# Optimization experiments

Measured on AMD Instinct MI355X. Metric: run time of the kernel, lower is better.

The kernel has to match this reference:

```python
"""Hybrid diffusion / flow-matching backbone layer over latent tokens with a context prefix.

Each layer (weights shared by context and latent tokens):
  1. half-step SwiGLU FFN (macaron #1), sandwich RMSNorm, adaLN shift/scale/gate, residual weight 1/2
  2. parallel token mixers on the same normalised, modulated input, with one combined input projection:
       A: bidirectional S5 diagonal complex state-space layer (groups of 16 channels -> 64-dim complex state),
          associative scan per direction, Re(C h) + D u, GELU, then a GLU up to D_MODEL
       B: bidirectional multi-scale retention (RetNet), chunkwise recurrent form, 2-D axial rotary on latent q/k,
          per-head RMS normalisation, swish output gate, projection to D_MODEL
     branches merged with per-channel sigmoid gates from the input, then one output projection;
     sandwich RMSNorm, adaLN gate, residual
  3. half-step SwiGLU FFN (macaron #2)
Context tokens are modulated by c_ctx and read only context; latent scans start from the final context state of
the same direction.

Inputs:  x (BATCH, SEQ, D_MODEL), c (BATCH, D_MODEL), ctx (BATCH, CTX_LEN, D_MODEL), c_ctx (D_MODEL,), weights.
Output:  latent stream (BATCH, SEQ, D_MODEL).
"""
import math
import jax, jax.numpy as jnp
from jax import lax
import numpy as np

D_MODEL = 2048
BATCH = 2
SEQ = 4096
DEPTH = 1

GRID_W = 64
CTX_LEN = 256
N_ADA = 9
D_FF = 5632
SSM_WIDTH = 1024
SSM_GROUP = 16
SSM_GROUPS = SSM_WIDTH // SSM_GROUP
SSM_STATE = 64
RET_HEADS = 8
RET_DK = 128
RET_DV = 256
RET_QK_WIDTH = RET_HEADS * RET_DK
RET_V_WIDTH = RET_HEADS * RET_DV
RET_CHUNK = 128
ROPE_BASE = 10000.0
NORM_EPS = 1e-6
MIX_SPLITS = (SSM_WIDTH, RET_QK_WIDTH, RET_QK_WIDTH, RET_V_WIDTH, RET_V_WIDTH, D_MODEL, D_MODEL)
MIX_IN_WIDTH = sum(MIX_SPLITS)


def rmsnorm(h, g):
    hf = h.astype(jnp.float32)
    hf = hf * lax.rsqrt(jnp.mean(hf * hf, axis=-1, keepdims=True) + NORM_EPS)
    return (hf * g.astype(jnp.float32)).astype(h.dtype)


def head_rmsnorm(o):
    of = o.astype(jnp.float32)
    return of * lax.rsqrt(jnp.mean(of * of, axis=-1, keepdims=True) + NORM_EPS)


def ada_pre(h, ada, i, g):
    return rmsnorm(h, g) * (1.0 + ada[:, :, 3 * i + 1]) + ada[:, :, 3 * i]


def ada_post(h, out, ada, i, g, res_w):
    return (h + res_w * ada[:, :, 3 * i + 2] * rmsnorm(out, g)).astype(h.dtype)


def swiglu(h, w_in, w_out):
    gt, up = jnp.split(h @ w_in, 2, axis=-1)
    return (jax.nn.silu(gt) * up) @ w_out


def _flip(t, axis, rev):
    return jnp.flip(t, axis=axis) if rev else t


def rope_1d(t, pos):
    half = t.shape[-1] // 2
    inv = ROPE_BASE ** (-jnp.arange(half, dtype=jnp.float32) / half)
    ang = pos.astype(jnp.float32)[:, None] * inv
    cos = jnp.cos(ang).astype(t.dtype)
    sin = jnp.sin(ang).astype(t.dtype)
    t1, t2 = t[..., :half], t[..., half:]
    return jnp.concatenate([t1 * cos - t2 * sin, t1 * sin + t2 * cos], axis=-1)


def rope_2d(t, row, col):
    half = t.shape[-1] // 2
    return jnp.concatenate([rope_1d(t[..., :half], row), rope_1d(t[..., half:], col)], axis=-1)


def split_heads(t, dh):
    b, l, _ = t.shape
    return t.reshape(b, l, -1, dh).transpose(0, 2, 1, 3)


def merge_heads(o):
    b, h, l, dh = o.shape
    return o.transpose(0, 2, 1, 3).reshape(b, l, h * dh)


def complex_affine_combine(e1, e2):
    a1r, a1i, b1r, b1i = e1
    a2r, a2i, b2r, b2i = e2
    ar = a2r * a1r - a2i * a1i
    ai = a2r * a1i + a2i * a1r
    br = a2r * b1r - a2i * b1i + b2r
    bi = a2r * b1i + a2i * b1r + b2i
    return ar, ai, br, bi


def s5_scan(u, lam_re, lam_im, log_step, b_re, b_im, c_re, c_im, h0_re, h0_im, with_output):
    """One S5 direction in forward time order.
    u: (B, L, G, SSM_GROUP) f32; lam: (G, P); log_step: (G,); b: (G, P, SSM_GROUP); c: (G, SSM_GROUP, P);
    h0: (B, G, P). Returns y (B, L, G, SSM_GROUP) or None, and final state (re, im) (B, G, P)."""
    f32 = jnp.float32
    lam_re, lam_im = lam_re.astype(f32), lam_im.astype(f32)
    b_re, b_im = b_re.astype(f32), b_im.astype(f32)
    step = jnp.exp(log_step.astype(f32))[:, None]
    mag = jnp.exp(lam_re * step)
    a_re, a_im = mag * jnp.cos(lam_im * step), mag * jnp.sin(lam_im * step)
    den = lam_re * lam_re + lam_im * lam_im
    num_re, num_im = a_re - 1.0, a_im
    k_re = (num_re * lam_re + num_im * lam_im) / den
    k_im = (num_im * lam_re - num_re * lam_im) / den
    bb_re = k_re[..., None] * b_re - k_im[..., None] * b_im
    bb_im = k_re[..., None] * b_im + k_im[..., None] * b_re
    x_re = jnp.einsum('blgc,gpc->lbgp', u, bb_re)
    x_im = jnp.einsum('blgc,gpc->lbgp', u, bb_im)
    x_re = x_re.at[0].add(a_re * h0_re - a_im * h0_im)
    x_im = x_im.at[0].add(a_re * h0_im + a_im * h0_re)
    seq_len = u.shape[1]
    ar = jnp.broadcast_to(a_re, (seq_len, 1) + a_re.shape)
    ai = jnp.broadcast_to(a_im, (seq_len, 1) + a_im.shape)
    _, _, h_re, h_im = lax.associative_scan(complex_affine_combine, (ar, ai, x_re, x_im), axis=0)
    final = (h_re[-1], h_im[-1])
    if not with_output:
        return None, final
    y = (jnp.einsum('lbgp,gcp->blgc', h_re, c_re.astype(f32))
         - jnp.einsum('lbgp,gcp->blgc', h_im, c_im.astype(f32)))
    return y, final


def retention_chunked(q, k, v, log_gamma, s0, strict, with_output):
    """Retention in forward time order, chunkwise recurrent form.
    o_i = q_i (gamma^(i+1) S_in + sum_{j<=i (or j<i if strict)} gamma^(i-j) k_j^T v_j).
    q, k: (B, H, L, dk); v: (B, H, L, dv); log_gamma: (H,) f32; s0: (B, H, dk, dv) f32.
    Returns o (B, H, L, dv) or None, and the final state (B, H, dk, dv)."""
    b, h, seq_len, dk = k.shape
    dv = v.shape[-1]
    n = seq_len // RET_CHUNK
    kc = k.reshape(b, h, n, RET_CHUNK, dk)
    vc = v.reshape(b, h, n, RET_CHUNK, dv)
    pos = jnp.arange(RET_CHUNK, dtype=jnp.float32)
    lg = log_gamma[:, None]
    w_end = jnp.exp(lg * (RET_CHUNK - 1.0 - pos))
    kv = jnp.einsum('bhncd,bhnce->nbhde', kc * w_end[None, :, None, :, None], vc)
    g_chunk = jnp.exp(log_gamma * RET_CHUNK)[None, :, None, None]

    def step(s, inc):
        return g_chunk * s + inc, s

    s_final, s_in = lax.scan(step, s0, kv)
    if not with_output:
        return None, s_final
    qc = q.reshape(b, h, n, RET_CHUNK, dk)
    diff = pos[:, None] - pos[None, :]
    mask = diff > 0 if strict else diff >= 0
    decay = jnp.where(mask, jnp.exp(lg[:, :, None] * jnp.where(mask, diff, 0.0)), 0.0)
    scores = jnp.einsum('bhnid,bhnjd->bhnij', qc, kc) * decay[None, :, None]
    o = jnp.einsum('bhnij,bhnje->bhnie', scores, vc)
    w_in = jnp.exp(lg * (pos + 1.0))
    o = o + jnp.einsum('bhnid,nbhde->bhnie', qc * w_in[None, :, None, :, None], s_in)
    return o.reshape(b, h, seq_len, dv), s_final


def merge_branches(y_ssm, o_ret, g, gs, gr, ssm_glu_w, ret_w_proj, mix_w_out):
    a = jax.nn.gelu(y_ssm)
    ga, gb = jnp.split(a @ ssm_glu_w, 2, axis=-1)
    ssm_branch = ga * jax.nn.sigmoid(gb)
    ret_branch = (jax.nn.silu(g) * o_ret) @ ret_w_proj
    merged = jax.nn.sigmoid(gs) * ssm_branch + jax.nn.sigmoid(gr) * ret_branch
    return merged @ mix_w_out


def token_mixer(u_x, u_c, w_in, lam_re, lam_im, log_step, b_re, b_im, c_re, c_im, d_skip,
                glu_w, decay_logit, ret_w_proj, w_out, with_ctx_out):
    f32 = jnp.float32
    b, seq_len, _ = u_x.shape
    ctx_len = u_c.shape[1]
    dt = u_x.dtype
    rows = seq_len // GRID_W
    row = jnp.repeat(jnp.arange(rows, dtype=jnp.int32), GRID_W)
    col = jnp.tile(jnp.arange(GRID_W, dtype=jnp.int32), rows)
    cuts = [int(v) for v in np.cumsum(MIX_SPLITS)[:-1]]
    s_x, q_x, k_x, v_x, g_x, gs_x, gr_x = jnp.split(u_x @ w_in, cuts, axis=-1)
    s_c, q_c, k_c, v_c, g_c, gs_c, gr_c = jnp.split(u_c @ w_in, cuts, axis=-1)

    us_x = s_x.astype(f32).reshape(b, seq_len, SSM_GROUPS, SSM_GROUP)
    us_c = s_c.astype(f32).reshape(b, ctx_len, SSM_GROUPS, SSM_GROUP)
    dg = d_skip.astype(f32).reshape(SSM_GROUPS, SSM_GROUP)
    y_x = dg * us_x
    y_c = dg * us_c
    h_zero = jnp.zeros((b, SSM_GROUPS, SSM_STATE), f32)
    for d in range(2):
        rev = d == 1
        prm = (lam_re[d], lam_im[d], log_step[d], b_re[d], b_im[d], c_re[d], c_im[d])
        yc_d, (hc_re, hc_im) = s5_scan(_flip(us_c, 1, rev), *prm, h_zero, h_zero, with_ctx_out)
        yx_d, _ = s5_scan(_flip(us_x, 1, rev), *prm, hc_re, hc_im, True)
        y_x = y_x + _flip(yx_d, 1, rev)
        if with_ctx_out:
            y_c = y_c + _flip(yc_d, 1, rev)

    q_scale = RET_DK ** -0.5
    qx = rope_2d(split_heads(q_x, RET_DK), row, col) * q_scale
    kx = rope_2d(split_heads(k_x, RET_DK), row, col)
    vx = split_heads(v_x, RET_DV)
    qc = split_heads(q_c, RET_DK) * q_scale
    kc = split_heads(k_c, RET_DK)
    vc = split_heads(v_c, RET_DV)
    log_gamma = jax.nn.log_sigmoid(decay_logit.astype(f32))
    s_zero = jnp.zeros((b, RET_HEADS, RET_DK, RET_DV), f32)
    ox_dirs = []
    oc_dirs = []
    for d in range(2):
        rev = d == 1
        oc_d, s_ctx = retention_chunked(_flip(qc, 2, rev), _flip(kc, 2, rev), _flip(vc, 2, rev),
                                        log_gamma[d], s_zero, rev, with_ctx_out)
        ox_d, _ = retention_chunked(_flip(qx, 2, rev), _flip(kx, 2, rev), _flip(vx, 2, rev),
                                    log_gamma[d], s_ctx, rev, True)
        ox_dirs.append(_flip(ox_d, 2, rev))
        if with_ctx_out:
            oc_dirs.append(_flip(oc_d, 2, rev))
    o_x = merge_heads(head_rmsnorm(ox_dirs[0] + ox_dirs[1])).astype(dt)

    out_x = merge_branches(y_x.reshape(b, seq_len, SSM_WIDTH).astype(dt), o_x, g_x, gs_x, gr_x,
                           glu_w, ret_w_proj, w_out)
    if not with_ctx_out:
        return out_x, None
    o_c = merge_heads(head_rmsnorm(oc_dirs[0] + oc_dirs[1])).astype(dt)
    out_c = merge_branches(y_c.reshape(b, ctx_len, SSM_WIDTH).astype(dt), o_c, g_c, gs_c, gr_c,
                           glu_w, ret_w_proj, w_out)
    return out_x, out_c


def setup_inputs(seed: int = 0) -> dict:
    key = jax.random.key(seed)
    ks = jax.random.split(key, 24)
    f32 = jnp.float32
    G, P, H = SSM_GROUPS, SSM_STATE, RET_HEADS

    def normal(k, shape, scale):
        return jax.random.normal(k, shape, f32) * scale

    n_idx = jnp.arange(P, dtype=f32)
    heads = jnp.arange(H, dtype=f32)
    decay_base = jnp.log(2.0 ** (5.0 + heads) - 1.0)
    return {
        "x": normal(ks[0], (BATCH, SEQ, D_MODEL), 1.0),
        "c": normal(ks[1], (BATCH, D_MODEL), 1.0),
        "ctx": normal(ks[2], (BATCH, CTX_LEN, D_MODEL), 1.0),
        "c_ctx": normal(ks[3], (D_MODEL,), 1.0),
        "ada_w": normal(ks[4], (DEPTH, D_MODEL, N_ADA * D_MODEL), 0.5 * D_MODEL ** -0.5),
        "ada_b": normal(ks[5], (DEPTH, N_ADA * D_MODEL), 0.02),
        "norm_g": 1.0 + normal(ks[6], (DEPTH, 6, D_MODEL), 0.02),
        "ffn_w_in": normal(ks[7], (DEPTH, 2, D_MODEL, 2 * D_FF), D_MODEL ** -0.5),
        "ffn_w_out": normal(ks[8], (DEPTH, 2, D_FF, D_MODEL), D_FF ** -0.5),
        "mix_w_in": normal(ks[9], (DEPTH, D_MODEL, MIX_IN_WIDTH), D_MODEL ** -0.5),
        "ssm_lam_re": -0.5 + normal(ks[10], (DEPTH, 2, G, P), 0.01),
        "ssm_lam_im": math.pi * n_idx + normal(ks[11], (DEPTH, 2, G, P), 0.01),
        "ssm_log_step": jax.random.uniform(ks[12], (DEPTH, 2, G), f32, math.log(1e-3), math.log(1e-1)),
        "ssm_b_re": normal(ks[13], (DEPTH, 2, G, P, SSM_GROUP), (2 * SSM_GROUP) ** -0.5),
        "ssm_b_im": normal(ks[14], (DEPTH, 2, G, P, SSM_GROUP), (2 * SSM_GROUP) ** -0.5),
        "ssm_c_re": normal(ks[15], (DEPTH, 2, G, SSM_GROUP, P), P ** -0.5),
        "ssm_c_im": normal(ks[16], (DEPTH, 2, G, SSM_GROUP, P), P ** -0.5),
        "ssm_d": normal(ks[17], (DEPTH, SSM_WIDTH), 1.0),
        "ssm_glu_w": normal(ks[18], (DEPTH, SSM_WIDTH, 2 * D_MODEL), SSM_WIDTH ** -0.5),
        "ret_decay_logit": decay_base + normal(ks[19], (DEPTH, 2, H), 0.05),
        "ret_w_proj": normal(ks[20], (DEPTH, RET_V_WIDTH, D_MODEL), RET_V_WIDTH ** -0.5),
        "mix_w_out": normal(ks[21], (DEPTH, D_MODEL, D_MODEL), D_MODEL ** -0.5),
    }


def reference(x, c, ctx, c_ctx, ada_w, ada_b, norm_g, ffn_w_in, ffn_w_out, mix_w_in,
              ssm_lam_re, ssm_lam_im, ssm_log_step, ssm_b_re, ssm_b_im, ssm_c_re, ssm_c_im,
              ssm_d, ssm_glu_w, ret_decay_logit, ret_w_proj, mix_w_out):
    b = x.shape[0]
    for l in range(DEPTH):
        last = l == DEPTH - 1
        g = norm_g[l]
        ada_x = (jax.nn.silu(c) @ ada_w[l] + ada_b[l]).reshape(b, 1, N_ADA, D_MODEL)
        ada_c = (jax.nn.silu(c_ctx) @ ada_w[l] + ada_b[l]).reshape(1, 1, N_ADA, D_MODEL)

        x = ada_post(x, swiglu(ada_pre(x, ada_x, 0, g[0]), ffn_w_in[l, 0], ffn_w_out[l, 0]), ada_x, 0, g[1], 0.5)
        ctx = ada_post(ctx, swiglu(ada_pre(ctx, ada_c, 0, g[0]), ffn_w_in[l, 0], ffn_w_out[l, 0]), ada_c, 0, g[1], 0.5)

        u_x = ada_pre(x, ada_x, 1, g[2])
        u_c = ada_pre(ctx, ada_c, 1, g[2])
        mix_x, mix_c = token_mixer(u_x, u_c, mix_w_in[l], ssm_lam_re[l], ssm_lam_im[l], ssm_log_step[l],
                                   ssm_b_re[l], ssm_b_im[l], ssm_c_re[l], ssm_c_im[l], ssm_d[l],
                                   ssm_glu_w[l], ret_decay_logit[l], ret_w_proj[l], mix_w_out[l],
                                   not last)
        x = ada_post(x, mix_x, ada_x, 1, g[3], 1.0)

        x = ada_post(x, swiglu(ada_pre(x, ada_x, 2, g[4]), ffn_w_in[l, 1], ffn_w_out[l, 1]), ada_x, 2, g[5], 0.5)
        if not last:
            ctx = ada_post(ctx, mix_c, ada_c, 1, g[3], 1.0)
            ctx = ada_post(ctx, swiglu(ada_pre(ctx, ada_c, 2, g[4]), ffn_w_in[l, 1], ffn_w_out[l, 1]), ada_c, 2, g[5], 0.5)
    return x
```

## Files before the change

kernel.hip:

```cpp
#include <hip/hip_runtime.h>
#include <cstdio>
#include <cstdint>

#define GAS __attribute__((address_space(1)))
#define LAS __attribute__((address_space(3)))
typedef unsigned short bf16;
typedef unsigned v4u __attribute__((ext_vector_type(4)));
typedef unsigned v2u __attribute__((ext_vector_type(2)));
typedef float f32x4 __attribute__((ext_vector_type(4)));
typedef float f32x2 __attribute__((ext_vector_type(2)));
typedef short bf16x8 __attribute__((ext_vector_type(8)));
typedef short bf16x4 __attribute__((ext_vector_type(4)));

constexpr int D = 2048, NB = 2, SEQ = 4096, MX = NB * SEQ, LC = 256, MC = NB * LC, MT = MX + MC;
constexpr int DFF = 5632, NFF = 2 * DFF, SW = 1024, NMIX = 11264, NH = 8, DK = 128, DV = 256, CH = 128, NCH = SEQ / CH;
constexpr int NADA = 9 * D;
constexpr float EPS = 1e-6f;
constexpr int NWAVES = 8;

constexpr size_t MiB = 1u << 20;
constexpr size_t WS_CTL = 0, CTL_ZERO_BYTES = 1 * MiB;
constexpr size_t WS_W1T = 1 * MiB, WS_W2T = 45 * MiB, WS_WMT = 67 * MiB, WS_WGT = 115 * MiB, WS_WPT = 123 * MiB, WS_WOT = 131 * MiB, WS_W3T = 139 * MiB, WS_W4T = 183 * MiB;
constexpr size_t WS_ABUF = 205 * MiB;
constexpr size_t WS_HBUF = 239 * MiB;
constexpr size_t WS_OBUF = 335 * MiB;
constexpr size_t WS_US = 403 * MiB;
constexpr size_t WS_Q = 420 * MiB, WS_QF = 436 * MiB, WS_QB = 452 * MiB;
constexpr size_t WS_K = 468 * MiB;
constexpr size_t WS_KFT = 484 * MiB, WS_KBT = 500 * MiB, WS_KFTC = 516 * MiB, WS_KBTC = 517 * MiB;
constexpr size_t WS_STREAM = WS_KFT;
constexpr size_t WS_VT = 518 * MiB, WS_VTC = 550 * MiB;
constexpr size_t WS_YF = 552 * MiB;
constexpr size_t WS_S5WE = WS_YF, WS_S5WY1 = WS_YF + 8 * MiB, WS_S5WY2 = WS_YF + 16 * MiB, WS_S5KT = WS_YF + 24 * MiB, WS_S5BRF = WS_YF + 26 * MiB, WS_S5APOW = WS_YF + 28 * MiB;
constexpr size_t WS_S5E = WS_ABUF, WS_S5ZH = WS_ABUF + 17 * MiB;
constexpr int S5_ROWS = 272;
constexpr size_t WS_AGLU = 584 * MiB;
constexpr size_t WS_TAB = 600 * MiB;
constexpr size_t WS_END = 602 * MiB;
constexpr size_t TAB_ROPE = 0, TAB_LG2 = 16384, TAB_AR = 32768, TAB_AI = 65536, TAB_END = 131072;
constexpr size_t TAB_MODV = 262144;
constexpr int CW_BAR = 4096;
constexpr size_t CTL_ADA = 65536;

#define RLX_AGENT __ATOMIC_RELAXED, __HIP_MEMORY_SCOPE_AGENT
#define LDS_WAIT() asm volatile("s_waitcnt lgkmcnt(0)" ::: "memory")
#define VM_WAIT() asm volatile("s_waitcnt vmcnt(0)" ::: "memory")

__device__ __forceinline__ unsigned f2bf(float f) { unsigned u = __builtin_bit_cast(unsigned, f); return (u + 0x7fffu + ((u >> 16) & 1u)) >> 16; }
__device__ __forceinline__ unsigned pk2(float lo, float hi) { return f2bf(lo) | (f2bf(hi) << 16); }
__device__ __forceinline__ unsigned cvt_pk_bf16(float lo, float hi) { unsigned r; asm volatile("v_cvt_pk_bf16_f32 %0, %1, %2" : "=v"(r) : "v"(lo), "v"(hi)); return r; }
__device__ __forceinline__ float bflo(unsigned w) { return __builtin_bit_cast(float, w << 16); }
__device__ __forceinline__ float bfhi(unsigned w) { return __builtin_bit_cast(float, w & 0xffff0000u); }
__device__ __forceinline__ float fast_sigmoid(float x) { return __builtin_amdgcn_rcpf(1.0f + __builtin_amdgcn_exp2f(-1.4426950408889634f * x)); }
__device__ __forceinline__ float fast_silu(float x) { return x * fast_sigmoid(x); }
__device__ __forceinline__ float gelu_tanh(float x) { const float u = 0.7978845608028654f * (x + 0.044715f * x * x * x); return x * fast_sigmoid(2.0f * u); }
__device__ __forceinline__ int lane_id() { return (int)__builtin_amdgcn_mbcnt_hi(~0u, __builtin_amdgcn_mbcnt_lo(~0u, 0u)); }
__device__ __forceinline__ float shfl_xor_l(float v, int mask, int lane) { return __builtin_bit_cast(float, __builtin_amdgcn_ds_bpermute((lane ^ mask) << 2, __builtin_bit_cast(int, v))); }
__device__ __forceinline__ float wave_sum(float v, int lane) {
#pragma unroll
    for (int o = 1; o < 64; o <<= 1) v += shfl_xor_l(v, o, lane);
    return v;
}

#define XB_TMO      128
#define XB_XCNT(j)  (256  + 64 * (j))
#define XB_XSUB(j)  (1280 + 64 * (j))
#define XB_XGEN(j)  (2304 + 64 * (j))
#define XB_TOP      3328
#define XB_TOPGEN   3392
#define XCD_BAR_WORDS 3456
#define XB_SPIN_CAP (1u << 18)
__device__ __forceinline__ unsigned xb_ld(unsigned* p)              { return __hip_atomic_load(p, __ATOMIC_RELAXED, __HIP_MEMORY_SCOPE_AGENT); }
__device__ __forceinline__ unsigned xb_add(unsigned* p, unsigned v) { return __hip_atomic_fetch_add(p, v, __ATOMIC_RELAXED, __HIP_MEMORY_SCOPE_AGENT); }
__device__ __forceinline__ unsigned xb_xcc_id() { return (unsigned)__builtin_amdgcn_s_getreg((3 << 11) | 20) & 0xFu; }
#define XB_SPIN(cond, bar) do { unsigned _sp = 0; while (cond) { __builtin_amdgcn_s_sleep(1); \
    if ((++_sp & 255u) == 0u) { if (xb_ld(&(bar)[XB_TMO])) break; if (_sp > XB_SPIN_CAP) { atomicAdd(&(bar)[XB_TMO], 1u); break; } } } } while (0)
struct XcdBarrier { unsigned* bar; unsigned x; volatile LAS unsigned* st; };
__device__ __forceinline__ XcdBarrier xcd_barrier_post(unsigned* bar, volatile LAS unsigned* st) {
    XcdBarrier b; b.bar = bar; b.x = xb_xcc_id(); b.st = st;
    if (threadIdx.x == 0) (void)xb_add(&bar[XB_XCNT(b.x)], 1u);
    return b;
}
__device__ __forceinline__ void xcd_barrier_complete(unsigned* bar, unsigned x, unsigned& nloc, unsigned& nx) {
    const unsigned G = gridDim.x * gridDim.y * gridDim.z;
    unsigned sum, cnt, mine, sp = 0u;
    for (;;) {
        sum = 0u; cnt = 0u; mine = 0u;
#pragma unroll
        for (unsigned j = 0; j < 16; ++j) { const unsigned c = xb_ld(&bar[XB_XCNT(j)]); sum += c; cnt += (c > 0u) ? 1u : 0u; mine = (j == x) ? c : mine; }
        if (sum == G) break;
        __builtin_amdgcn_s_sleep(1);
        if ((++sp & 255u) == 0u) { if (xb_ld(&bar[XB_TMO])) break; if (sp > XB_SPIN_CAP) { atomicAdd(&bar[XB_TMO], 1u); break; } }
    }
    nloc = mine > 0u ? mine : 1u; nx = cnt > 0u ? cnt : 1u;
}
__device__ __forceinline__ void xcd_barrier(const XcdBarrier& b) {
    asm volatile("s_waitcnt vmcnt(0)" ::: "memory");
    __syncthreads();
    if (threadIdx.x == 0) {
        unsigned* bar = b.bar;
        __builtin_amdgcn_s_waitcnt(0);
        unsigned nloc = b.st[0], nx = b.st[1];
        if (nloc == 0u) { xcd_barrier_complete(bar, b.x, nloc, nx); b.st[0] = nloc; b.st[1] = nx; }
        const unsigned old = xb_add(&bar[XB_XSUB(b.x)], 1u);
        const unsigned gen = old / nloc;
        if (old + 1u == (gen + 1u) * nloc) {
            __builtin_amdgcn_fence(__ATOMIC_RELEASE, "agent");
            asm volatile("s_waitcnt vmcnt(0)" ::: "memory");
            const unsigned og = xb_add(&bar[XB_TOP], 1u);
            const unsigned tg = og / nx;
            if (og + 1u == (tg + 1u) * nx) xb_add(&bar[XB_TOPGEN], 1u);
            else XB_SPIN(xb_ld(&bar[XB_TOPGEN]) == tg, bar);
            __builtin_amdgcn_fence(__ATOMIC_ACQUIRE, "agent");
            xb_add(&bar[XB_XGEN(b.x)], 1u);
            asm volatile("s_waitcnt vmcnt(0)" ::: "memory");
        } else {
            XB_SPIN(xb_ld(&bar[XB_XGEN(b.x)]) == gen, bar);
            __builtin_amdgcn_fence(__ATOMIC_ACQUIRE, "agent");
            asm volatile("s_waitcnt vmcnt(0)" ::: "memory");
        }
    }
    __syncthreads();
}

namespace pg8 {
constexpr int BM = 256, BK = 64, HALF = 128, HTB = HALF * BK * 2, STAGE_BYTES = 8 * HTB, NXCD = 8;
__device__ __forceinline__ int lds_byte(int r, int c) { const int st = (r >> 4) * 2 + (c >> 5), rr = r & 15, cc = c & 31, ob = rr * 64 + cc * 2; return st * 1024 + (ob ^ (((ob >> 9) & 1) << 5)); }
__device__ __forceinline__ void stage_rc(int b, int& R, int& C) { const int st = b / 1024, sb = b % 1024, swz = sb ^ (((sb >> 9) & 1) << 5); R = (st >> 1) * 16 + swz / 64; C = (st & 1) * 32 + (swz % 64) / 2; }
__device__ __forceinline__ int perm32(int rho) { const int n = rho >> 4, i = rho & 15; return 8 * (i >> 2) + 4 * n + (i & 3); }

struct Unit {
    const char* A; const char* B; unsigned info;
    __device__ __forceinline__ int pm() const { return (int)(info & 255u); }
    __device__ __forceinline__ int pn() const { return (int)((info >> 8) & 255u); }
    __device__ __forceinline__ int kind() const { return (int)((info >> 16) & 15u); }
    __device__ __forceinline__ int nt() const { return (int)((info >> 20) & 255u); }
    __device__ __forceinline__ int cont() const { return (int)((info >> 28) & 1u); }
};
__device__ __forceinline__ Unit make_unit(const char* A, const char* B, int pm, int pn, int kind, int nt, int cont) { return Unit{A, B, (unsigned)pm | ((unsigned)pn << 8) | ((unsigned)kind << 16) | ((unsigned)nt << 20) | ((unsigned)cont << 28)}; }
__device__ __forceinline__ int xcd_remap(int L, int nwg) { const int q = nwg / NXCD, r = nwg % NXCD, xcd = L % NXCD, off = L / NXCD; return (xcd < r ? xcd * (q + 1) : r * (q + 1) + (xcd - r) * q) + off; }

template <class Epi, class Sched>
__device__ __forceinline__ void gemm_phase(LAS unsigned char* lds, const int K, const Sched& S, const Epi& E, const int wave_) {
    int tid = wave_ * 64 + lane_id(); asm volatile("" : "+v"(tid));
    const int wid = wave_, lane = tid & 63, wr = wid >> 2, wc = wid & 3, fr = lane & 15, fq = lane >> 4;
    unsigned voffA[2], voffB[2];
#pragma unroll
    for (int i = 0; i < 2; ++i) { int R, C; stage_rc(tid * 16 + i * 8192, R, C); const int Rb = (R & ~31) + perm32(R & 31);
        voffA[i] = (unsigned)(R * K + C) * 2u; voffB[i] = (unsigned)(Rb * K + C) * 2u; }
    const size_t kstep = (size_t)(BK * 2);
    const size_t hstep = (size_t)HALF * K * 2;
    const unsigned ldsw = (unsigned)wid * 1024u;
    const int aoff = lds_byte(wr * 64 + fr, fq * 8), boff = lds_byte(wc * 32 + fr, fq * 8);
#define PG8_SA(b, h) (((b) * 2 + (h)) * HTB)
#define PG8_SB(b, h) ((4 + (b) * 2 + (h)) * HTB)
#define PG8_STAGE(bufoff, gbase, voff) do { _Pragma("unroll") for (int _i = 0; _i < 2; ++_i) \
        __builtin_amdgcn_global_load_lds((const unsigned*)((const char*)(gbase) + (voff)[_i]), (LAS unsigned*)(lds + (bufoff) + ldsw + _i * 8192), 16, 0, 0); } while (0)
#define PG8_LDA(dst, b, h) do { _Pragma("unroll") for (int m = 0; m < 4; ++m) _Pragma("unroll") for (int k = 0; k < 2; ++k) dst[m][k] = *(const LAS bf16x8*)(lds + PG8_SA(b, h) + aoff + m * 2048 + k * 1024); } while (0)
#define PG8_LDB(dst, b, h) do { _Pragma("unroll") for (int n = 0; n < 2; ++n) _Pragma("unroll") for (int k = 0; k < 2; ++k) dst[n][k] = *(const LAS bf16x8*)(lds + PG8_SB(b, h) + boff + n * 2048 + k * 1024); } while (0)
#define PG8_MMA(ai, bj, At, Bt) do { __builtin_amdgcn_s_setprio(1); _Pragma("unroll") for (int m = 0; m < 4; ++m) _Pragma("unroll") for (int n = 0; n < 2; ++n) _Pragma("unroll") for (int k = 0; k < 2; ++k) \
        acc[ai][bj][m][n] = __builtin_amdgcn_mfma_f32_16x16x32_bf16(Bt[n][k], At[m][k], acc[ai][bj][m][n], 0, 0, 0); __builtin_amdgcn_s_setprio(0); } while (0)
#define PG8_WAIT_V(n) asm volatile("s_waitcnt vmcnt(" #n ")" ::: "memory")
#define PG8_WAIT_L(n) asm volatile("s_waitcnt lgkmcnt(" #n ")" ::: "memory")
#define PG8_BAR __builtin_amdgcn_s_barrier()
#define PG8_SCHED __builtin_amdgcn_sched_barrier(0)
    Unit cur, nxt; int ui = 0;
    if (!S.next(0, cur)) return;
    f32x4 acc[2][2][4][2];
#pragma unroll
    for (int a = 0; a < 2; ++a)
#pragma unroll
        for (int b = 0; b < 2; ++b)
#pragma unroll
            for (int m = 0; m < 4; ++m)
#pragma unroll
                for (int n = 0; n < 2; ++n) acc[a][b][m][n] = (f32x4){0.f, 0.f, 0.f, 0.f};
    bf16x8 At[4][2], B0[2][2], B1[2][2];
    const char* cA = cur.A; const char* cB = cur.B;
    PG8_STAGE(PG8_SB(0, 0), cB, voffB); PG8_STAGE(PG8_SB(0, 1), cB + hstep, voffB); PG8_STAGE(PG8_SA(0, 0), cA, voffA); PG8_STAGE(PG8_SA(0, 1), cA + hstep, voffA);
    if (wr == 1) PG8_BAR;
    PG8_WAIT_V(2); PG8_BAR;
    PG8_STAGE(PG8_SB(1, 0), cB + kstep, voffB); PG8_STAGE(PG8_SA(1, 0), cA + kstep, voffA); PG8_STAGE(PG8_SB(1, 1), cB + hstep + kstep, voffB);
    PG8_WAIT_V(6); PG8_BAR;
    for (;;) {
        const bool has_next = S.next(ui + 1, nxt);
        const char* nA = has_next ? nxt.A : cA; const char* nB = has_next ? nxt.B : cB;
        const int nt = cur.nt();
        for (int t = 0; t < nt; t += 2) {
            const bool last = (t == nt - 2);
            const char* a1 = cA + (size_t)(t + 1) * kstep;
            const char* a2 = last ? nA : cA + (size_t)(t + 2) * kstep; const char* b2 = last ? nB : cB + (size_t)(t + 2) * kstep;
            const char* a3 = a2 + kstep; const char* b3 = b2 + kstep;
            PG8_LDB(B0, 0, 0); PG8_LDB(B1, 0, 1); PG8_SCHED; PG8_LDA(At, 0, 0); PG8_STAGE(PG8_SA(1, 1), a1 + hstep, voffA);
            PG8_WAIT_V(8); PG8_WAIT_L(0); PG8_BAR; PG8_MMA(0, 0, At, B0); PG8_MMA(0, 1, At, B1); PG8_BAR; PG8_SCHED;
            PG8_LDA(At, 0, 1); PG8_STAGE(PG8_SB(0, 0), b2, voffB); PG8_STAGE(PG8_SB(0, 1), b2 + hstep, voffB); PG8_STAGE(PG8_SA(0, 0), a2, voffA);
            PG8_WAIT_V(8); PG8_WAIT_L(0); PG8_BAR; PG8_MMA(1, 0, At, B0); PG8_MMA(1, 1, At, B1); PG8_BAR; PG8_SCHED;
            PG8_LDB(B0, 1, 0); PG8_LDB(B1, 1, 1); PG8_SCHED; PG8_LDA(At, 1, 0); PG8_STAGE(PG8_SA(0, 1), a2 + hstep, voffA);
            PG8_WAIT_V(8); PG8_WAIT_L(0); PG8_BAR; PG8_MMA(0, 0, At, B0); PG8_MMA(0, 1, At, B1); PG8_BAR; PG8_SCHED;
            PG8_LDA(At, 1, 1); PG8_STAGE(PG8_SB(1, 0), b3, voffB); PG8_STAGE(PG8_SB(1, 1), b3 + hstep, voffB); PG8_STAGE(PG8_SA(1, 0), a3, voffA);
            PG8_WAIT_V(8); PG8_WAIT_L(0); PG8_BAR; PG8_MMA(1, 0, At, B0); PG8_MMA(1, 1, At, B1); PG8_BAR; PG8_SCHED;
        }
        if (wr == 0) PG8_BAR;
        if (!cur.cont()) E(acc, cur, wr, wc, fr, fq);
        if (!has_next) break;
        if (!cur.cont()) {
#pragma unroll
        for (int a = 0; a < 2; ++a)
#pragma unroll
            for (int b = 0; b < 2; ++b)
#pragma unroll
                for (int m = 0; m < 4; ++m)
#pragma unroll
                    for (int n = 0; n < 2; ++n) acc[a][b][m][n] = (f32x4){0.f, 0.f, 0.f, 0.f};
        }
        cur = nxt; cA = nA; cB = nB; ++ui;
        if (wr == 1) PG8_BAR;
    }
    PG8_WAIT_V(0);
    PG8_BAR;
#undef PG8_SA
#undef PG8_SB
#undef PG8_STAGE
#undef PG8_LDA
#undef PG8_LDB
#undef PG8_MMA
#undef PG8_WAIT_V
#undef PG8_WAIT_L
#undef PG8_BAR
#undef PG8_SCHED
}

struct GridOrder {
    const char* A; const char* B; size_t tstep; int nM, nN, nwg, G, c, nt;
    __device__ __forceinline__ void init(const void* A_, const void* B_, int K, int nM_, int nN_, int G_, int c_) { A = (const char*)A_; B = (const char*)B_; tstep = (size_t)BM * K * 2; nM = nM_; nN = nN_; nwg = nM * nN; G = G_; c = c_; nt = K / BK; }
    __device__ __forceinline__ bool next(int i, Unit& u) const {
        const long L = (long)i * G + c; if (L >= nwg) return false;
        int wgid;
        if ((nwg & 63) == 0 && (nM & 7) == 0) {
            const int q = nwg >> 3, xcd = (int)L & 7, off = (int)L >> 3, blk = off >> 6;
            int o2 = off;
            if (blk < (q >> 6)) { const int rem = off & 63, half = rem >> 5, j = rem & 31; o2 = (blk << 6) + ((j >> 2) << 3) + half * 4 + (j & 3); }
            wgid = xcd * q + o2;
        } else wgid = xcd_remap((int)L, nwg);
        const int nig = 8 * nN, gid = wgid / nig, fm = gid * 8, gsz = (nM - fm) < 8 ? (nM - fm) : 8;
        const int pm = fm + ((wgid % nig) % gsz), pn = (wgid % nig) / gsz;
        u = make_unit(A + (size_t)pm * tstep, B + (size_t)pn * tstep, pm, pn, 0, nt, 0); return true;
    }
};
}

typedef f32x4 Acc[2][2][4][2];
struct EpiSwiGLU {
    bf16* Hid;
    __device__ __forceinline__ void operator()(const Acc& acc, const pg8::Unit& u, int wr, int wc, int fr0, int fq0) const {
        int fr = fr0, fq = fq0; asm volatile("" : "+v"(fr), "+v"(fq));
        const int row0 = u.pm() * 256 + wr * 64 + fr, col0 = u.pn() * 128 + wc * 32 + 8 * fq;
#pragma unroll
        for (int ai = 0; ai < 2; ++ai)
#pragma unroll
            for (int m = 0; m < 4; ++m) {
                float v[8];
#pragma unroll
                for (int n = 0; n < 2; ++n)
#pragma unroll
                    for (int j = 0; j < 4; ++j) v[4 * n + j] = fast_silu(acc[ai][0][m][n][j]) * acc[ai][1][m][n][j];
                v4u w; w.x = cvt_pk_bf16(v[0], v[1]); w.y = cvt_pk_bf16(v[2], v[3]); w.z = cvt_pk_bf16(v[4], v[5]); w.w = cvt_pk_bf16(v[6], v[7]);
                *(v4u*)(Hid + (size_t)(row0 + ai * 128 + m * 16) * DFF + col0) = w;
            }
    }
};
struct EpiO16 {
    bf16* C; int ldc;
    __device__ __forceinline__ void operator()(const Acc& acc, const pg8::Unit& u, int wr, int wc, int fr0, int fq0) const {
        int fr = fr0, fq = fq0; asm volatile("" : "+v"(fr), "+v"(fq));
        const int row0 = u.pm() * 256 + wr * 64 + fr, col0 = u.pn() * 256 + wc * 32 + 8 * fq;
#pragma unroll
        for (int ai = 0; ai < 2; ++ai)
#pragma unroll
            for (int m = 0; m < 4; ++m) { bf16* rowp = C + (size_t)(row0 + ai * 128 + m * 16) * ldc + col0;
#pragma unroll
                for (int bj = 0; bj < 2; ++bj) { const f32x4 a = acc[ai][bj][m][0], b = acc[ai][bj][m][1];
                    v4u w; w.x = cvt_pk_bf16(a[0], a[1]); w.y = cvt_pk_bf16(a[2], a[3]); w.z = cvt_pk_bf16(b[0], b[1]); w.w = cvt_pk_bf16(b[2], b[3]);
                    *(v4u*)(rowp + bj * 128) = w; } }
    }
};
struct EpiGLU {
    const bf16* SGS; bf16* out;
    __device__ __forceinline__ void operator()(const Acc& acc, const pg8::Unit& u, int wr, int wc, int fr0, int fq0) const {
        int fr = fr0, fq = fq0; asm volatile("" : "+v"(fr), "+v"(fq));
        const int row0 = u.pm() * 256 + wr * 64 + fr, col0 = u.pn() * 128 + wc * 32 + 8 * fq;
#pragma unroll
        for (int ai = 0; ai < 2; ++ai)
#pragma unroll
            for (int m = 0; m < 4; ++m) {
                const size_t off = (size_t)(row0 + ai * 128 + m * 16) * D + col0;
                const v4u s = *(const v4u*)(SGS + off);
                const float sg[8] = {bflo(s.x), bfhi(s.x), bflo(s.y), bfhi(s.y), bflo(s.z), bfhi(s.z), bflo(s.w), bfhi(s.w)};
                float v[8];
#pragma unroll
                for (int n = 0; n < 2; ++n)
#pragma unroll
                    for (int j = 0; j < 4; ++j) v[4 * n + j] = acc[ai][0][m][n][j] * fast_sigmoid(acc[ai][1][m][n][j]) * sg[4 * n + j];
                v4u w; w.x = cvt_pk_bf16(v[0], v[1]); w.y = cvt_pk_bf16(v[2], v[3]); w.z = cvt_pk_bf16(v[4], v[5]); w.w = cvt_pk_bf16(v[6], v[7]);
                *(v4u*)(out + off) = w;
            }
    }
};
struct EpiMerge {
    const bf16* SGR; bf16* mg;
    __device__ __forceinline__ void operator()(const Acc& acc, const pg8::Unit& u, int wr, int wc, int fr0, int fq0) const {
        int fr = fr0, fq = fq0; asm volatile("" : "+v"(fr), "+v"(fq));
        const int row0 = u.pm() * 256 + wr * 64 + fr, col0 = u.pn() * 256 + wc * 32 + 8 * fq;
#pragma unroll
        for (int ai = 0; ai < 2; ++ai)
#pragma unroll
            for (int m = 0; m < 4; ++m)
#pragma unroll
                for (int bj = 0; bj < 2; ++bj) {
                    const size_t off = (size_t)(row0 + ai * 128 + m * 16) * D + col0 + bj * 128;
                    const v4u s = *(const v4u*)(SGR + off), p = *(const v4u*)(mg + off);
                    const float sg[8] = {bflo(s.x), bfhi(s.x), bflo(s.y), bfhi(s.y), bflo(s.z), bfhi(s.z), bflo(s.w), bfhi(s.w)};
                    const float pp[8] = {bflo(p.x), bfhi(p.x), bflo(p.y), bfhi(p.y), bflo(p.z), bfhi(p.z), bflo(p.w), bfhi(p.w)};
                    float v[8];
#pragma unroll
                    for (int n = 0; n < 2; ++n)
#pragma unroll
                        for (int j = 0; j < 4; ++j) v[4 * n + j] = pp[4 * n + j] + sg[4 * n + j] * acc[ai][bj][m][n][j];
                    v4u w; w.x = cvt_pk_bf16(v[0], v[1]); w.y = cvt_pk_bf16(v[2], v[3]); w.z = cvt_pk_bf16(v[4], v[5]); w.w = cvt_pk_bf16(v[6], v[7]);
                    *(v4u*)(mg + off) = w;
                }
    }
};

constexpr int CTX_SPLIT = 4;
constexpr size_t WS_SLAB = WS_Q;
struct Ffn1DownOrder {
    const char* A; const char* B; int G, c;
    static constexpr int NBIG = (MX / 256) * (D / 256), NSMALL = (MC / 256) * (D / 256) * CTX_SPLIT;
    __device__ __forceinline__ bool next(int i, pg8::Unit& u) const {
        const long L = (long)i * G + c; if (L >= NBIG + NSMALL) return false;
        const size_t tstep = (size_t)256 * DFF * 2;
        int pm, pn, kind, nt; size_t koff;
        if (L < NBIG) { const int w = pg8::xcd_remap((int)L, NBIG); const int nig = 8 * 8, gid = w / nig, r = w % nig; pm = gid * 8 + (r & 7); pn = r >> 3; kind = 0; nt = DFF / 64; koff = 0; }
        else { const int w = (int)L - NBIG, sp = w & 3, t = w >> 2; pm = 32 + (t & 1); pn = t >> 1; kind = 1 + sp; nt = DFF / 64 / CTX_SPLIT; koff = (size_t)sp * (DFF / CTX_SPLIT) * 2; }
        u = pg8::make_unit(A + (size_t)pm * tstep + koff, B + (size_t)pn * tstep + koff, pm, pn, kind, nt, 0); return true;
    }
};
struct EpiFfn1Down {
    bf16* O; float* slab;
    __device__ __forceinline__ void operator()(const Acc& acc, const pg8::Unit& u, int wr, int wc, int fr0, int fq0) const {
        int fr = fr0, fq = fq0; asm volatile("" : "+v"(fr), "+v"(fq));
        const int row0 = u.pm() * 256 + wr * 64 + fr, col0 = u.pn() * 256 + wc * 32 + 8 * fq;
        if (u.kind() == 0) {
#pragma unroll
            for (int ai = 0; ai < 2; ++ai)
#pragma unroll
                for (int m = 0; m < 4; ++m) { bf16* rowp = O + (size_t)(row0 + ai * 128 + m * 16) * D + col0;
#pragma unroll
                    for (int bj = 0; bj < 2; ++bj) { const f32x4 a = acc[ai][bj][m][0], b = acc[ai][bj][m][1];
                        v4u w; w.x = cvt_pk_bf16(a[0], a[1]); w.y = cvt_pk_bf16(a[2], a[3]); w.z = cvt_pk_bf16(b[0], b[1]); w.w = cvt_pk_bf16(b[2], b[3]);
                        *(v4u*)(rowp + bj * 128) = w; } }
        } else {
            float* C = slab + (size_t)(u.kind() - 1) * MC * D - (size_t)MX * D;
#pragma unroll
            for (int ai = 0; ai < 2; ++ai)
#pragma unroll
                for (int m = 0; m < 4; ++m) { float* rowp = C + (size_t)(row0 + ai * 128 + m * 16) * D + col0;
#pragma unroll
                    for (int bj = 0; bj < 2; ++bj) { *(f32x4*)(rowp + bj * 128) = acc[ai][bj][m][0]; *(f32x4*)(rowp + bj * 128 + 4) = acc[ai][bj][m][1]; } }
        }
    }
};

enum { MK_S = 0, MK_Q = 1, MK_K = 2, MK_G = 3, MK_GS = 4, MK_GR = 5, MK_KT = 6, MK_VT = 7 };
struct EpiMix {
    unsigned char* ws;
    __device__ __forceinline__ void operator()(const Acc& acc, const pg8::Unit& u, int wr, int wc, int fr0, int fq0) const {
        int fr = fr0, fq = fq0; asm volatile("" : "+v"(fr), "+v"(fq));
        bf16* const US = (bf16*)(ws + WS_US); bf16* const Q = (bf16*)(ws + WS_Q); bf16* const KN = (bf16*)(ws + WS_K);
        bf16* const SG = (bf16*)(ws + WS_HBUF); bf16* const SGS = (bf16*)(ws + WS_HBUF + 32 * MiB); bf16* const SGR = (bf16*)(ws + WS_HBUF + 64 * MiB);
        bf16* const KFTC = (bf16*)(ws + WS_KFTC);
        bf16* const VT = (bf16*)(ws + WS_VT); bf16* const VTC = (bf16*)(ws + WS_VTC);
        const f32x2* const rope = (const f32x2*)(ws + WS_TAB + TAB_ROPE);
        const float* const lg2 = (const float*)(ws + WS_TAB + TAB_LG2);
        const int kind = u.kind();
        if (kind == MK_S) {
#pragma unroll
            for (int ai = 0; ai < 2; ++ai)
#pragma unroll
                for (int m = 0; m < 4; ++m) {
                    const int row = u.pm() * 256 + ai * 128 + wr * 64 + m * 16 + fr;
                    int b_, crow;
                    if (row < MX) { b_ = row >> 12; crow = (row & (SEQ - 1)) >> 4; } else { b_ = (row - MX) >> 8; crow = 256 + (((row - MX) & (LC - 1)) >> 4); }
                    const int s = row & 15;
#pragma unroll
                    for (int bj = 0; bj < 2; ++bj) {
                        const int ch = u.pn() * 256 + bj * 128 + wc * 32 + 8 * fq, g = ch >> 4, c0 = ch & 15;
                        const f32x4 a = acc[ai][bj][m][0], b = acc[ai][bj][m][1];
                        v4u w; w.x = cvt_pk_bf16(a[0], a[1]); w.y = cvt_pk_bf16(a[2], a[3]); w.z = cvt_pk_bf16(b[0], b[1]); w.w = cvt_pk_bf16(b[2], b[3]);
                        *(v4u*)(US + ((size_t)((b_ * 64 + g) * S5_ROWS + crow)) * 256 + s * 16 + c0) = w;
                    }
                }
        } else if (kind == MK_G || kind == MK_GS || kind == MK_GR) {
            bf16* dst = kind == MK_G ? SG : (kind == MK_GS ? SGS : SGR);
            const int row0 = u.pm() * 256 + wr * 64 + fr, col0 = u.pn() * 256 + wc * 32 + 8 * fq;
#pragma unroll
            for (int ai = 0; ai < 2; ++ai)
#pragma unroll
                for (int m = 0; m < 4; ++m)
#pragma unroll
                    for (int bj = 0; bj < 2; ++bj) {
                        float v[8];
#pragma unroll
                        for (int n = 0; n < 2; ++n)
#pragma unroll
                            for (int j = 0; j < 4; ++j) { const float x = acc[ai][bj][m][n][j]; const float s = fast_sigmoid(x); v[4 * n + j] = kind == MK_G ? x * s : s; }
                        v4u w; w.x = cvt_pk_bf16(v[0], v[1]); w.y = cvt_pk_bf16(v[2], v[3]); w.z = cvt_pk_bf16(v[4], v[5]); w.w = cvt_pk_bf16(v[6], v[7]);
                        *(v4u*)(dst + (size_t)(row0 + ai * 128 + m * 16) * D + col0 + bj * 128) = w;
                    }
        } else if (kind == MK_Q || kind == MK_K) {
            const int p = wc >> 1, i0 = 16 * (wc & 1) + 4 * fq;
            const int d0 = 64 * p + i0;
            const bool isctx = u.pm() >= 32;
            f32x4 cs0[8], cs1[8];
#pragma unroll
            for (int am = 0; am < 8; ++am) {
                const int row = u.pm() * 256 + (am >> 2) * 128 + wr * 64 + (am & 3) * 16 + fr;
                const int l = row & (SEQ - 1), pos = p ? (l & 63) : (l >> 6);
                if (!isctx) { cs0[am] = *(const f32x4*)(rope + pos * 32 + i0); cs1[am] = *(const f32x4*)(rope + pos * 32 + i0 + 2); }
                else { cs0[am] = (f32x4){1.f, 0.f, 1.f, 0.f}; cs1[am] = cs0[am]; }
            }
#pragma unroll
            for (int ai = 0; ai < 2; ++ai)
#pragma unroll
                for (int m = 0; m < 4; ++m) {
                    const int am = ai * 4 + m;
                    const int row = u.pm() * 256 + ai * 128 + wr * 64 + m * 16 + fr;
                    const float cc[4] = {cs0[am][0], cs0[am][2], cs1[am][0], cs1[am][2]}, ss[4] = {cs0[am][1], cs0[am][3], cs1[am][1], cs1[am][3]};
#pragma unroll
                    for (int bj = 0; bj < 2; ++bj) {
                        const int head = 2 * u.pn() + bj;
                        float y1[4], y2[4];
#pragma unroll
                        for (int j = 0; j < 4; ++j) { const float x1 = acc[ai][bj][m][0][j], x2 = acc[ai][bj][m][1][j]; y1[j] = x1 * cc[j] - x2 * ss[j]; y2[j] = x1 * ss[j] + x2 * cc[j]; }
                        const int cpos = 32 * wc + 8 * fq;
                        v4u w;
                        if (kind == MK_K) {
                            w.x = cvt_pk_bf16(y1[0], y1[1]); w.y = cvt_pk_bf16(y1[2], y1[3]); w.z = cvt_pk_bf16(y2[0], y2[1]); w.w = cvt_pk_bf16(y2[2], y2[3]);
                            if (!isctx) *(v4u*)(KN + (size_t)row * 1024 + head * 128 + cpos) = w;
                            else *(v4u*)(KFTC + (size_t)(row - MX) * 1024 + head * 128 + cpos) = w;
                        } else {
                            const float qs = 0.08838834764831845f;
                            w.x = cvt_pk_bf16(y1[0] * qs, y1[1] * qs); w.y = cvt_pk_bf16(y1[2] * qs, y1[3] * qs); w.z = cvt_pk_bf16(y2[0] * qs, y2[1] * qs); w.w = cvt_pk_bf16(y2[2] * qs, y2[3] * qs);
                            *(v4u*)(Q + (size_t)row * 1024 + head * 128 + cpos) = w;
                        }
                    }
                }
        } else if (kind == MK_VT) {
            const bool isctx = u.pn() >= 32;
#pragma unroll
            for (int ai = 0; ai < 2; ++ai)
#pragma unroll
                for (int m = 0; m < 4; ++m) {
                    const int f = u.pm() * 256 + ai * 128 + wr * 64 + m * 16 + fr;
#pragma unroll
                    for (int bj = 0; bj < 2; ++bj) {
                        const f32x4 a = acc[ai][bj][m][0], b = acc[ai][bj][m][1];
                        v4u w; w.x = cvt_pk_bf16(a[0], a[1]); w.y = cvt_pk_bf16(a[2], a[3]); w.z = cvt_pk_bf16(b[0], b[1]); w.w = cvt_pk_bf16(b[2], b[3]);
                        const int tc = bj * 128 + wc * 32 + 8 * fq;
                        if (!isctx) { const int tok = u.pn() * 256 + tc, b_ = tok >> 12, l = tok & (SEQ - 1); *(v4u*)(VT + ((size_t)(b_ * 2048 + f) * SEQ + l)) = w; }
                        else { const int b_ = u.pn() - 32; *(v4u*)(VTC + ((size_t)(b_ * 2048 + f) * LC + tc)) = w; }
                    }
                }
        }
    }
};
struct MixOrder {
    const char* U; const char* WM; int G, c;
    static constexpr int N_NORM = 32 * 36, N_CTXS = 16, N_SWAP = 8 * 34, NWG = N_NORM + N_CTXS + N_SWAP;
    __device__ __forceinline__ bool next(int i, pg8::Unit& u) const {
        const long L = (long)i * G + c; if (L >= NWG) return false;
        int w = pg8::xcd_remap((int)L, NWG);
        const size_t tstep = (size_t)256 * D * 2;
        int at, bt, pm, pn, kind;
        bool swapped = false;
        if (w < N_NORM) {
            const int nig = 8 * 36, gid = w / nig, r = w % nig, ct = r >> 3;
            pm = gid * 8 + (r & 7); at = pm;
            if (ct < 4) { bt = ct; kind = MK_S; pn = ct; } else if (ct < 8) { bt = ct; kind = MK_Q; pn = ct - 4; } else if (ct < 12) { bt = ct; kind = MK_K; pn = ct - 8; }
            else if (ct < 20) { bt = ct + 8; kind = MK_G; pn = ct - 12; } else if (ct < 28) { bt = ct + 8; kind = MK_GS; pn = ct - 20; } else { bt = ct + 8; kind = MK_GR; pn = ct - 28; }
        } else if (w < N_NORM + N_CTXS) {
            w -= N_NORM; pm = 32 + (w & 1); at = pm; const int ct = w >> 1;
            if (ct < 4) { bt = ct; pn = ct; kind = MK_S; } else { bt = ct + 4; pn = ct - 4; kind = MK_K; }
        } else {
            w -= N_NORM + N_CTXS; swapped = true;
            const int tt = w >> 3, ft = w & 7;
            bt = tt; pn = tt; at = 12 + ft; pm = ft; kind = MK_VT;
        }
        const char* abase = swapped ? WM : U; const char* bbase = swapped ? U : WM;
        u = pg8::make_unit(abase + (size_t)at * tstep, bbase + (size_t)bt * tstep, pm, pn, kind, D / 64, 0);
        return true;
    }
};

constexpr int RING_BYTES = 131072, LDSCTL_OFF = 143360, MISC_OFF = LDSCTL_OFF + 320, LDS_BYTES = 147456;
struct Args { const float* in[22]; float* out; unsigned char* ws; };
struct Frame {
    LAS unsigned char* lds; volatile LAS unsigned* MISC; unsigned* ctl;
    int wave, vcu, G;
    float* out; unsigned char* ws;
};
typedef const Args __attribute__((address_space(4)))* KArgsPtr;
__device__ __forceinline__ KArgsPtr kargs() { KArgsPtr p = (KArgsPtr)__builtin_amdgcn_kernarg_segment_ptr(); asm volatile("" : "+s"(p)); return p; }
#define FIN(k) ((const float*)kargs()->in[k])

__device__ __forceinline__ int map_pair(int n, int half) { const int h = n < half ? n : n - half, up = n >= half; return 256 * (h >> 7) + 128 * up + (h & 127); }
__device__ __forceinline__ int map_mix(int n) {
    if (n < 1024 || n >= 3072) return n;
    const int base = n & ~127, d = n & 127, p = d >> 6, e = d & 63, s = e >> 5, i = e & 31, t = 32 * p + i;
    return base + 32 * (t >> 4) + 8 * ((t >> 2) & 3) + 4 * s + (t & 3);
}
template <int MAPID>
__device__ __forceinline__ void transpose_item(const float* W, int ldw, int K, int nblk, bf16* WT, int row_off, int half, LAS float* scr, int item, int lane) {
    const int kb = item / nblk, nb = item % nblk, k0 = 64 * kb, n0 = 32 * nb;
    float wv[32];
#pragma unroll
    for (int i = 0; i < 32; ++i) wv[i] = __builtin_nontemporal_load(W + (size_t)(k0 + 2 * i + (lane >> 5)) * ldw + n0 + (lane & 31));
#pragma unroll
    for (int i = 0; i < 32; ++i) scr[(2 * i + (lane >> 5)) * 33 + (lane & 31)] = wv[i];
    LDS_WAIT(); asm volatile("" ::: "memory");
    const int c = lane & 7;
#pragma unroll
    for (int j = 0; j < 4; ++j) { const int n = (lane >> 3) + 8 * j; const LAS float* s = scr + (8 * c) * 33 + n;
        v4u o; o.x = pk2(s[0 * 33], s[1 * 33]); o.y = pk2(s[2 * 33], s[3 * 33]); o.z = pk2(s[4 * 33], s[5 * 33]); o.w = pk2(s[6 * 33], s[7 * 33]);
        const int nn = n0 + n; const int dr = MAPID == 0 ? nn : (MAPID == 1 ? map_pair(nn, half) : map_mix(nn));
        *(v4u*)(WT + (size_t)(row_off + dr) * K + k0 + 8 * c) = o; }
    LDS_WAIT(); asm volatile("" ::: "memory");
}
__device__ __forceinline__ void sincos_d(double x, double& s, double& c) {
    const double TWO_PI = 6.283185307179586476925286766559;
    x -= TWO_PI * __builtin_rint(x / TWO_PI);
    const double h = 0.125 * x, h2 = h * h;
    double sn = h * (1.0 + h2 * (-1.0 / 6 + h2 * (1.0 / 120 + h2 * (-1.0 / 5040 + h2 * (1.0 / 362880 + h2 * (-1.0 / 39916800 + h2 * (1.0 / 6227020800.0)))))));
    double cs = 1.0 + h2 * (-0.5 + h2 * (1.0 / 24 + h2 * (-1.0 / 720 + h2 * (1.0 / 40320 + h2 * (-1.0 / 3628800 + h2 * (1.0 / 479001600.0 + h2 * (-1.0 / 87178291200.0)))))));
#pragma unroll
    for (int k = 0; k < 3; ++k) { const double s2 = 2.0 * sn * cs, c2 = 1.0 - 2.0 * sn * sn; sn = s2; cs = c2; }
    s = sn; c = cs;
}
__device__ __forceinline__ double exp_d(double x) {
    const double y = x * (1.0 / 4096.0);
    double e = 1.0 + y * (1.0 + y * (0.5 + y * (1.0 / 6 + y * (1.0 / 24 + y * (1.0 / 120 + y * (1.0 / 720))))));
#pragma unroll
    for (int k = 0; k < 12; ++k) e = e * e;
    return e;
}
__device__ __forceinline__ double log1p_small_d(double z) {
    const double t = z / (2.0 + z), t2 = t * t;
    return 2.0 * t * (1.0 + t2 * (1.0 / 3 + t2 * (1.0 / 5 + t2 * (1.0 / 7 + t2 * (1.0 / 9 + t2 * (1.0 / 11))))));
}

constexpr int CV_I1 = (D / 64) * (NFF / 32), CV_I2 = (DFF / 64) * (D / 32), CV_IM = (D / 64) * (NMIX / 32), CV_IG = (SW / 64) * (2 * D / 32), CV_IP = (D / 64) * (D / 32);
constexpr int CV_N0 = CV_I1 + CV_I2, CV_N1 = CV_IM + CV_IG + 2 * CV_IP, CV_N2 = CV_I1 + CV_I2;
constexpr int CV_G1_CUS = 40, CV_G2_CUS = 192, CV_G3_CUS = 96;
constexpr int CV_L1_G1 = CV_G1_CUS * NWAVES * 12, CV_L1_G2 = CV_G2_CUS * NWAVES * 7, CV_L2_G3 = CV_G3_CUS * NWAVES * 14;
static_assert(CV_L1_G1 + CV_L1_G2 <= CV_N1 && CV_L2_G3 <= CV_N2, "conversion split");
__device__ __forceinline__ void conv_item(unsigned char* ws, int list, int r, LAS float* scr, int lane_) {
    if (list == 0) {
        if (r < CV_I1) { transpose_item<1>(FIN(7), NFF, D, NFF / 32, (bf16*)(ws + WS_W1T), 0, DFF, scr, r, lane_); return; } r -= CV_I1;
        transpose_item<0>(FIN(8), D, DFF, D / 32, (bf16*)(ws + WS_W2T), 0, 0, scr, r, lane_);
    } else if (list == 1) {
        if (r < CV_IM) { transpose_item<2>(FIN(9), NMIX, D, NMIX / 32, (bf16*)(ws + WS_WMT), 0, 0, scr, r, lane_); return; } r -= CV_IM;
        if (r < CV_IG) { transpose_item<1>(FIN(18), 2 * D, SW, 2 * D / 32, (bf16*)(ws + WS_WGT), 0, D, scr, r, lane_); return; } r -= CV_IG;
        if (r < CV_IP) { transpose_item<0>(FIN(20), D, D, D / 32, (bf16*)(ws + WS_WPT), 0, 0, scr, r, lane_); return; } r -= CV_IP;
        transpose_item<0>(FIN(21), D, D, D / 32, (bf16*)(ws + WS_WOT), 0, 0, scr, r, lane_);
    } else {
        if (r < CV_I1) { transpose_item<1>(FIN(7) + (size_t)D * NFF, NFF, D, NFF / 32, (bf16*)(ws + WS_W3T), 0, DFF, scr, r, lane_); return; } r -= CV_I1;
        transpose_item<0>(FIN(8) + (size_t)DFF * D, D, DFF, D / 32, (bf16*)(ws + WS_W4T), 0, 0, scr, r, lane_);
    }
}
__device__ __forceinline__ void conv_range(Frame& F, int list, int begin, int end, int wi, int nw) {
    int lane_ = lane_id(); asm volatile("" : "+v"(lane_));
    LAS float* scr = (LAS float*)(F.lds + F.wave * 16384);
    for (int it = begin + wi; it < end; it += nw) conv_item(F.ws, list, it, scr, lane_);
}

__device__ __forceinline__ void phase_prologue(Frame& F0, const Args& args, const bool do_ada) {
    Frame& F = F0; int lane_ = lane_id(); asm volatile("" : "+v"(lane_));
    LAS float* scr = (LAS float*)(F.lds + F.wave * 16384);
    const int gw = F.vcu * NWAVES + F.wave, NGW = F.G * NWAVES;
    unsigned char* ws = F.ws;
    {
        const int gt = gw * 64 + lane_, NT = NGW * 64;
        unsigned char* tab = ws + WS_TAB;
        for (int idx = gt; idx < 2048; idx += NT) {
            const int pos = idx >> 5, i = idx & 31;
            const double inv = exp_d(-(double)i * (9.210340371976182736 / 32.0));
            double s, c; sincos_d((double)pos * inv, s, c);
            ((f32x2*)(tab + TAB_ROPE))[idx] = (f32x2){(float)c, (float)s};
        }
        for (int idx = gt; idx < 16; idx += NT) {
            const double x = (double)FIN(19)[idx];
            ((float*)(tab + TAB_LG2))[idx] = (float)(-log1p_small_d(exp_d(-x)) * 1.4426950408889634074);
        }
        for (int idx = gt; idx < 2 * 64 * 64; idx += NT) {
            const int dg = idx >> 6, p = idx & 63;
            const double lr = (double)FIN(10)[idx], li = (double)FIN(11)[idx], step = exp_d((double)FIN(12)[dg]);
            const double mag = exp_d(lr * step); double sn, cs; sincos_d(li * step, sn, cs);
            const double ar = mag * cs, ai = mag * sn, den = lr * lr + li * li, nr = ar - 1.0, ni = ai;
            const double kr = (nr * lr + ni * li) / den, ki = (ni * lr - nr * li) / den;
            ((float*)(tab + TAB_AR))[idx] = (float)ar; ((float*)(tab + TAB_AI))[idx] = (float)ai;
            { f32x2* apw = (f32x2*)(ws + WS_S5APOW) + (size_t)dg * 17 * 64 + p; double pr = 1.0, pi = 0.0;
              for (int k = 0; k < 17; ++k) { apw[k * 64] = (f32x2){(float)pr, (float)pi}; const double t = pr * ar - pi * ai; pi = pr * ai + pi * ar; pr = t; } }
            float* brf = (float*)(ws + WS_S5BRF) + (size_t)idx * 32;
            const float* bre = FIN(13) + (size_t)idx * 16; const float* bim = FIN(14) + (size_t)idx * 16;
            for (int c = 0; c < 16; ++c) { const double br = (double)bre[c], bi = (double)bim[c];
                brf[2 * c] = (float)(kr * br - ki * bi); brf[2 * c + 1] = (float)(kr * bi + ki * br); }
        }
    }
    if (do_ada) {
        float* ADA = (float*)(ws + WS_CTL + CTL_ADA);
        const float* aw = FIN(4);
        for (int it = gw; it < 16 * 72; it += NGW) {
            const int kc = it / 72, cb = it % 72, k0 = kc * 128, col = cb * 256 + 4 * lane_;
            for (int i = lane_; i < 384; i += 64) { const int v = i >> 7, k = i & 127; const float x = v == 0 ? FIN(1)[k0 + k] : (v == 1 ? FIN(1)[D + k0 + k] : FIN(3)[k0 + k]); scr[i] = x / (1.0f + __expf(-x)); }
            LDS_WAIT(); asm volatile("" ::: "memory");
            f32x4 a0 = {0.f, 0.f, 0.f, 0.f}, a1 = a0, a2 = a0;
#pragma unroll 8
            for (int k = 0; k < 128; ++k) { const f32x4 w = __builtin_nontemporal_load((const f32x4*)(aw + (size_t)(k0 + k) * NADA + col)); a0 += w * scr[k]; a1 += w * scr[128 + k]; a2 += w * scr[256 + k]; }
#pragma unroll
            for (int j = 0; j < 4; ++j) { __hip_atomic_fetch_add(ADA + col + j, a0[j], RLX_AGENT); __hip_atomic_fetch_add(ADA + NADA + col + j, a1[j], RLX_AGENT); __hip_atomic_fetch_add(ADA + 2 * NADA + col + j, a2[j], RLX_AGENT); }
            LDS_WAIT(); asm volatile("" ::: "memory");
        }
    }
    {
        const bool tails = (F.G == 256);
        const int b1 = tails ? CV_L1_G1 + CV_L1_G2 : 0, b2 = tails ? CV_L2_G3 : 0;
        const int n0 = CV_N0, n1 = CV_N1 - b1, n2 = CV_N2 - b2;
        for (int it = gw; it < n0 + n1 + n2; it += NGW) {
            if (it < n2) conv_item(ws, 2, b2 + it, scr, lane_);
            else if (it < n2 + n1) conv_item(ws, 1, b1 + it - n2, scr, lane_);
            else conv_item(ws, 0, it - n2 - n1, scr, lane_);
        }
    }
}

__device__ __forceinline__ void build_modv(Frame& F, const Args& args) {
    int lane_ = lane_id(); asm volatile("" : "+v"(lane_));
    const int gt = (F.vcu * NWAVES + F.wave) * 64 + lane_, NT = F.G * NWAVES * 64;
    const float* ADA = (const float*)(F.ws + WS_CTL + CTL_ADA); const float* adab = FIN(5); const float* ng = FIN(6);
    float* MV = (float*)(F.ws + WS_TAB + TAB_MODV);
    for (int idx = gt; idx < 27 * (D / 4); idx += NT) {
        const int c = (idx % (D / 4)) * 4, v = idx / (D / 4), av = v % 3, i = (v / 3) % 3, kind = v / 9;
        const float* ada = ADA + (size_t)av * NADA;
        f32x4 o;
        if (kind == 0) o = ((i == 1) ? 1.0f : 0.5f) * (*(const f32x4*)(ada + (3 * i + 2) * D + c) + *(const f32x4*)(adab + (3 * i + 2) * D + c)) * *(const f32x4*)(ng + (2 * i + 1) * D + c);
        else if (kind == 1) o = *(const f32x4*)(ng + (2 * i) * D + c) * (*(const f32x4*)(ada + (3 * i + 1) * D + c) + *(const f32x4*)(adab + (3 * i + 1) * D + c) + 1.0f);
        else o = *(const f32x4*)(ada + (3 * i) * D + c) + *(const f32x4*)(adab + (3 * i) * D + c);
        *(f32x4*)(MV + (size_t)v * D + c) = o;
    }
}
template <int MODE>
__device__ __forceinline__ void phase_rows(Frame& F0, const Args& args) {
    Frame& F = F0; int lane_ = lane_id(); asm volatile("" : "+v"(lane_));
    const int gw = F.vcu * NWAVES + F.wave, NGW = F.G * NWAVES;
    const float* ADA = (const float*)(F.ws + WS_CTL + CTL_ADA);
    const float* adab = FIN(5); const float* ng = FIN(6);
    const float* MV = (const float*)(F.ws + WS_TAB + TAB_MODV);
    const bf16* O = (const bf16*)(F.ws + WS_OBUF);
    bf16* A = (bf16*)(F.ws + WS_ABUF);
    const int nrows = (MODE <= 1) ? MT : MX;
    constexpr int ipost = MODE >= 1 ? MODE - 1 : 0, ipre = MODE <= 2 ? MODE : 0;
    int cur_av = -1;
    f32x4 cf[8], gsv[8], shv[8];
    for (int r = gw; r < nrows; r += NGW) {
        const int av = r < MX ? (r >> 12) : 2;
        if (av != cur_av) {
            cur_av = av;
#pragma unroll
            for (int j = 0; j < 8; ++j) { const int c = 256 * j + 4 * lane_;
                if (MODE == 0) { const float* ada = ADA + (size_t)av * NADA;
                    shv[j] = *(const f32x4*)(ada + c) + *(const f32x4*)(adab + c);
                    gsv[j] = *(const f32x4*)(ng + c) * (*(const f32x4*)(ada + D + c) + *(const f32x4*)(adab + D + c) + 1.0f); }
                else {
                    cf[j] = *(const f32x4*)(MV + (size_t)((0 * 3 + ipost) * 3 + av) * D + c);
                    if (MODE <= 2) { gsv[j] = *(const f32x4*)(MV + (size_t)((1 * 3 + ipre) * 3 + av) * D + c); shv[j] = *(const f32x4*)(MV + (size_t)((2 * 3 + ipre) * 3 + av) * D + c); } } }
        }
        f32x4 h[8];
        if (MODE <= 1) { const float* hsrc = r < MX ? FIN(0) + (size_t)r * D : FIN(2) + (size_t)(r - MX) * D;
#pragma unroll
            for (int j = 0; j < 8; ++j) h[j] = __builtin_nontemporal_load((const f32x4*)(hsrc + 256 * j + 4 * lane_)); }
        else { const bf16* hsrc = (const bf16*)(F.ws + WS_STREAM) + (size_t)r * D;
#pragma unroll
            for (int j = 0; j < 8; ++j) { const v2u t = __builtin_nontemporal_load((const v2u*)(hsrc + 256 * j + 4 * lane_)); h[j] = (f32x4){bflo(t.x), bfhi(t.x), bflo(t.y), bfhi(t.y)}; } }
        if (MODE >= 1) {
            f32x4 o[8]; float ss = 0.f;
#pragma unroll
            for (int j = 0; j < 8; ++j) {
                if (MODE == 1 && r >= MX) { const float* sl = (const float*)(F.ws + WS_SLAB) + (size_t)(r - MX) * D + 256 * j + 4 * lane_; f32x4 a = *(const f32x4*)sl;
#pragma unroll
                    for (int s = 1; s < CTX_SPLIT; ++s) a += *(const f32x4*)(sl + (size_t)s * MC * D);
                    o[j] = a; }
                else { const v2u t = __builtin_nontemporal_load((const v2u*)(O + (size_t)r * D + 256 * j + 4 * lane_)); o[j] = (f32x4){bflo(t.x), bfhi(t.x), bflo(t.y), bfhi(t.y)}; }
                ss += (o[j][0] * o[j][0] + o[j][1] * o[j][1]) + (o[j][2] * o[j][2] + o[j][3] * o[j][3]); }
            const float rstd = 1.0f / sqrtf(wave_sum(ss, lane_) * (1.0f / D) + EPS);
#pragma unroll
            for (int j = 0; j < 8; ++j) h[j] = h[j] + rstd * (cf[j] * o[j]);
            if (r < MX) {
                if (MODE == 3) {
#pragma unroll
                    for (int j = 0; j < 8; ++j) __builtin_nontemporal_store(h[j], (f32x4*)(F.out + (size_t)r * D + 256 * j + 4 * lane_));
                } else {
                    bf16* so = (bf16*)(F.ws + WS_STREAM) + (size_t)r * D;
#pragma unroll
                    for (int j = 0; j < 8; ++j) { v2u w; w.x = cvt_pk_bf16(h[j][0], h[j][1]); w.y = cvt_pk_bf16(h[j][2], h[j][3]); __builtin_nontemporal_store(w, (v2u*)(so + 256 * j + 4 * lane_));
                        h[j] = (f32x4){bflo(w.x), bfhi(w.x), bflo(w.y), bfhi(w.y)}; }
                }
            }
        }
        if (MODE <= 2) {
            float ss = 0.f;
#pragma unroll
            for (int j = 0; j < 8; ++j) ss += (h[j][0] * h[j][0] + h[j][1] * h[j][1]) + (h[j][2] * h[j][2] + h[j][3] * h[j][3]);
            const float rstd = 1.0f / sqrtf(wave_sum(ss, lane_) * (1.0f / D) + EPS);
#pragma unroll
            for (int j = 0; j < 8; ++j) { const f32x4 v = (h[j] * rstd) * gsv[j] + shv[j];
                v2u w; w.x = cvt_pk_bf16(v[0], v[1]); w.y = cvt_pk_bf16(v[2], v[3]);
                *(v2u*)(A + (size_t)r * D + 256 * j + 4 * lane_) = w; }
        }
    }
}

__device__ __forceinline__ void s5_tables1(Frame& F, const Args& args) {
    int lane_ = lane_id(); asm volatile("" : "+v"(lane_));
    const int gt = (F.vcu * NWAVES + F.wave) * 64 + lane_, NT = F.G * NWAVES * 64;
    const f32x2* APW = (const f32x2*)(F.ws + WS_S5APOW);
    const float* BRF = (const float*)(F.ws + WS_S5BRF);
    const float* cre = FIN(15); const float* cim = FIN(16);
    float* KT = (float*)(F.ws + WS_S5KT); bf16* WE = (bf16*)(F.ws + WS_S5WE); bf16* WY2 = (bf16*)(F.ws + WS_S5WY2);
    for (int idx = gt; idx < 64 * 2 * 16 * 16 * 4; idx += NT) {
        const int c4 = idx & 3, c = (idx >> 2) & 15, k = (idx >> 6) & 15, dir = (idx >> 10) & 1, g = idx >> 11, dg = dir * 64 + g;
        const f32x2* ap = APW + (size_t)(dg * 17 + k) * 64; const float* cr = cre + (dg * 16 + c) * 64; const float* ci = cim + (dg * 16 + c) * 64;
        const float* br = BRF + (size_t)dg * 64 * 32 + c4 * 8;
        f32x4 acc = {0.f, 0.f, 0.f, 0.f};
#pragma unroll 8
        for (int p = 0; p < 64; ++p) {
            const f32x2 a = ap[p]; const float Cr = cr[p], Ci = ci[p], Gr = Cr * a[0] - Ci * a[1], Gi = Cr * a[1] + Ci * a[0];
            const f32x4 b0 = *(const f32x4*)(br + p * 32), b1 = *(const f32x4*)(br + p * 32 + 4);
            acc[0] += Gr * b0[0] - Gi * b0[1]; acc[1] += Gr * b0[2] - Gi * b0[3]; acc[2] += Gr * b1[0] - Gi * b1[1]; acc[3] += Gr * b1[2] - Gi * b1[3];
        }
        *(f32x4*)(KT + ((size_t)((g * 2 + dir) * 16 + k) * 16 + c) * 16 + c4 * 4) = acc;
    }
    for (int idx = gt; idx < 64 * 256 * 16; idx += NT) {
        const int s = idx & 15, r = (idx >> 4) & 255, g = idx >> 12, dir = r >> 7, part = (r >> 6) & 1, p = r & 63, dg = dir * 64 + g;
        const f32x2 a = APW[(size_t)(dg * 17 + (dir ? s : 15 - s)) * 64 + p]; const float pr = a[0], pi = a[1];
        const f32x4* b4 = (const f32x4*)(BRF + (size_t)(dg * 64 + p) * 32);
        float v[16];
#pragma unroll
        for (int j = 0; j < 8; ++j) { const f32x4 q = b4[j]; v[2 * j] = part ? (pr * q[1] + pi * q[0]) : (pr * q[0] - pi * q[1]); v[2 * j + 1] = part ? (pr * q[3] + pi * q[2]) : (pr * q[2] - pi * q[3]); }
        bf16* o = WE + ((size_t)(g * 256 + r)) * 256 + s * 16;
        v4u w0, w1; w0.x = pk2(v[0], v[1]); w0.y = pk2(v[2], v[3]); w0.z = pk2(v[4], v[5]); w0.w = pk2(v[6], v[7]); w1.x = pk2(v[8], v[9]); w1.y = pk2(v[10], v[11]); w1.z = pk2(v[12], v[13]); w1.w = pk2(v[14], v[15]);
        *(v4u*)o = w0; *(v4u*)(o + 8) = w1;
    }
    for (int idx = gt; idx < 64 * 256 * 32; idx += NT) {
        const int cb = idx & 31, row = (idx >> 5) & 255, g = idx >> 13, t = row >> 4, c = row & 15, col0 = 8 * cb, dir = col0 >> 7, part = (col0 >> 6) & 1, p0 = col0 & 63, dg = dir * 64 + g;
        const f32x2* ap = APW + (size_t)(dg * 17 + (dir ? 16 - t : t + 1)) * 64 + p0; const float* cr = cre + (dg * 16 + c) * 64 + p0; const float* ci = cim + (dg * 16 + c) * 64 + p0;
        float v[8];
#pragma unroll
        for (int j = 0; j < 8; ++j) { const f32x2 a = ap[j]; const float Cr = cr[j], Ci = ci[j]; v[j] = part ? -(Cr * a[1] + Ci * a[0]) : (Cr * a[0] - Ci * a[1]); }
        v4u w; w.x = pk2(v[0], v[1]); w.y = pk2(v[2], v[3]); w.z = pk2(v[4], v[5]); w.w = pk2(v[6], v[7]);
        *(v4u*)(WY2 + ((size_t)(g * 256 + row)) * 256 + col0) = w;
    }
}
__device__ __forceinline__ void s5_tables2(Frame& F, const Args& args) {
    int lane_ = lane_id(); asm volatile("" : "+v"(lane_));
    const int gt = (F.vcu * NWAVES + F.wave) * 64 + lane_, NT = F.G * NWAVES * 64;
    const float* KT = (const float*)(F.ws + WS_S5KT); bf16* WY1 = (bf16*)(F.ws + WS_S5WY1); const float* dskip = FIN(17);
    for (int idx = gt; idx < 64 * 256 * 16; idx += NT) {
        const int s = idx & 15, row = (idx >> 4) & 255, g = idx >> 12, t = row >> 4, c = row & 15;
        float v[16];
#pragma unroll
        for (int j = 0; j < 16; ++j) v[j] = 0.f;
        if (s <= t) { const f32x4* k4 = (const f32x4*)(KT + ((size_t)((g * 2 + 0) * 16 + (t - s)) * 16 + c) * 16);
#pragma unroll
            for (int j = 0; j < 4; ++j) { const f32x4 q = k4[j]; v[4 * j] += q[0]; v[4 * j + 1] += q[1]; v[4 * j + 2] += q[2]; v[4 * j + 3] += q[3]; } }
        if (s >= t) { const f32x4* k4 = (const f32x4*)(KT + ((size_t)((g * 2 + 1) * 16 + (s - t)) * 16 + c) * 16);
#pragma unroll
            for (int j = 0; j < 4; ++j) { const f32x4 q = k4[j]; v[4 * j] += q[0]; v[4 * j + 1] += q[1]; v[4 * j + 2] += q[2]; v[4 * j + 3] += q[3]; } }
        if (s == t) { const float dk = dskip[16 * g + c];
#pragma unroll
            for (int j = 0; j < 16; ++j) v[j] += (j == c) ? dk : 0.f; }
        bf16* o = WY1 + ((size_t)(g * 256 + row)) * 256 + s * 16;
        v4u w0, w1; w0.x = pk2(v[0], v[1]); w0.y = pk2(v[2], v[3]); w0.z = pk2(v[4], v[5]); w0.w = pk2(v[6], v[7]); w1.x = pk2(v[8], v[9]); w1.y = pk2(v[10], v[11]); w1.z = pk2(v[12], v[13]); w1.w = pk2(v[14], v[15]);
        *(v4u*)o = w0; *(v4u*)(o + 8) = w1;
    }
}
struct S5EOrder {
    const char* ZU; const char* WE; int G, c;
    __device__ __forceinline__ bool next(int i, pg8::Unit& u) const {
        const long L = (long)i * G + c; if (L >= 256) return false;
        const int bg = (int)L >> 1, rt = (int)L & 1, g = bg & 63;
        u = pg8::make_unit(ZU + ((size_t)(bg * S5_ROWS + 256 * rt)) * 512, WE + (size_t)g * 256 * 512, bg, rt, 0, 4, 0); return true;
    }
};
struct EpiS5E {
    bf16* E;
    __device__ __forceinline__ void operator()(const Acc& acc, const pg8::Unit& u, int wr, int wc, int fr0, int fq0) const {
        int fr = fr0, fq = fq0; asm volatile("" : "+v"(fr), "+v"(fq));
#pragma unroll
        for (int ai = 0; ai < 2; ++ai)
#pragma unroll
            for (int m = 0; m < 4; ++m) {
                const int crow = 256 * u.pn() + ai * 128 + wr * 64 + m * 16 + fr;
                if (crow < S5_ROWS) {
#pragma unroll
                    for (int bj = 0; bj < 2; ++bj) {
                        const f32x4 a = acc[ai][bj][m][0], b = acc[ai][bj][m][1];
                        v4u w; w.x = cvt_pk_bf16(a[0], a[1]); w.y = cvt_pk_bf16(a[2], a[3]); w.z = cvt_pk_bf16(b[0], b[1]); w.w = cvt_pk_bf16(b[2], b[3]);
                        *(v4u*)(E + ((size_t)(u.pm() * S5_ROWS + crow)) * 256 + bj * 128 + wc * 32 + 8 * fq) = w;
                    }
                }
            }
    }
};
struct S5YOrder {
    const char* ZU; const char* ZH; const char* WY1; const char* WY2; int G, c;
    __device__ __forceinline__ bool next(int i, pg8::Unit& u) const {
        const int bg = (i >> 1) * G + c, seg = i & 1; if (bg >= NB * 64) return false;
        const int g = bg & 63;
        const char* a = seg == 0 ? ZU + ((size_t)(bg * S5_ROWS)) * 512 : ZH + ((size_t)(bg * 256)) * 512;
        const char* b = (seg == 0 ? WY1 : WY2) + (size_t)g * 256 * 512;
        u = pg8::make_unit(a, b, bg, 0, 0, 4, seg == 0 ? 1 : 0); return true;
    }
};
struct EpiS5Y {
    bf16* AGLU;
    __device__ __forceinline__ void operator()(const Acc& acc, const pg8::Unit& u, int wr, int wc, int fr0, int fq0) const {
        int fr = fr0, fq = fq0; asm volatile("" : "+v"(fr), "+v"(fq));
        const int b_ = u.pm() >> 6, g = u.pm() & 63;
#pragma unroll
        for (int ai = 0; ai < 2; ++ai)
#pragma unroll
            for (int m = 0; m < 4; ++m) {
                const int chunk = ai * 128 + wr * 64 + m * 16 + fr;
#pragma unroll
                for (int bj = 0; bj < 2; ++bj) {
                    const int cc = bj * 128 + wc * 32 + 8 * fq, t = cc >> 4, c0 = cc & 15;
                    const f32x4 a = acc[ai][bj][m][0], b = acc[ai][bj][m][1];
                    v4u w; w.x = cvt_pk_bf16(gelu_tanh(a[0]), gelu_tanh(a[1])); w.y = cvt_pk_bf16(gelu_tanh(a[2]), gelu_tanh(a[3])); w.z = cvt_pk_bf16(gelu_tanh(b[0]), gelu_tanh(b[1])); w.w = cvt_pk_bf16(gelu_tanh(b[2]), gelu_tanh(b[3]));
                    *(v4u*)(AGLU + ((size_t)(b_ * SEQ + chunk * 16 + t)) * SW + 16 * g + c0) = w;
                }
            }
    }
};
__device__ __forceinline__ void s5_scan_bg(Frame& F, int bg, int tid) {
    const bf16* E = (const bf16*)(F.ws + WS_S5E); bf16* ZH = (bf16*)(F.ws + WS_S5ZH);
    LAS bf16* EL = (LAS bf16*)F.lds;
    { v4u ev[17];
      static_assert(S5_ROWS * 32 == 17 * NWAVES * 64, "E block pieces");
#pragma unroll
      for (int k = 0; k < 17; ++k) ev[k] = *(const v4u*)(E + (size_t)bg * S5_ROWS * 256 + (size_t)(tid + k * NWAVES * 64) * 8);
#pragma unroll
      for (int k = 0; k < 17; ++k) *(LAS v4u*)(EL + (tid + k * NWAVES * 64) * 8) = ev[k]; }
    __syncthreads();
    if (tid < 128) {
        const int dir = tid >> 6, p = tid & 63, g = bg & 63;
        float ar = ((const float*)(F.ws + WS_TAB + TAB_AR))[(dir * 64 + g) * 64 + p], ai = ((const float*)(F.ws + WS_TAB + TAB_AI))[(dir * 64 + g) * 64 + p];
#pragma unroll
        for (int k = 0; k < 4; ++k) { const float nr = ar * ar - ai * ai, ni = 2.f * ar * ai; ar = nr; ai = ni; }
        LAS bf16* col = EL + dir * 128 + p;
        float hr = 0.f, hi = 0.f;
        for (int k0 = 0; k0 < S5_ROWS; k0 += 16) {
            float er[16], ei[16], orr[16], oi[16];
#pragma unroll
            for (int j = 0; j < 16; ++j) { const int k = k0 + j, row = dir ? (S5_ROWS - 1 - k) : (k < 16 ? 256 + k : k - 16); er[j] = bflo((unsigned)col[row * 256]); ei[j] = bflo((unsigned)col[row * 256 + 64]); }
#pragma unroll
            for (int j = 0; j < 16; ++j) { orr[j] = hr; oi[j] = hi; const float nr = ar * hr - ai * hi + er[j], ni = ar * hi + ai * hr + ei[j]; hr = nr; hi = ni; }
#pragma unroll
            for (int j = 0; j < 16; ++j) { const int k = k0 + j, row = dir ? (S5_ROWS - 1 - k) : (k < 16 ? 256 + k : k - 16); col[row * 256] = (bf16)f2bf(orr[j]); col[row * 256 + 64] = (bf16)f2bf(oi[j]); }
        }
    }
    __syncthreads();
#pragma unroll
    for (int k = 0; k < 16; ++k) { const int i = tid + k * NWAVES * 64; *(v4u*)(ZH + (size_t)bg * 256 * 256 + (size_t)i * 8) = *(const LAS v4u*)(EL + i * 8); }
    __syncthreads();
}

constexpr int RS_PITCH = 136;
constexpr int RS_BUF = (128 + 32) * RS_PITCH * 2;
__device__ __forceinline__ void phase_rstate(Frame& F) {
    const bf16* KNL = (const bf16*)(F.ws + WS_K); const bf16* KNC = (const bf16*)(F.ws + WS_KFTC);
    const bf16* VT = (const bf16*)(F.ws + WS_VT); const bf16* VTC = (const bf16*)(F.ws + WS_VTC);
    bf16* SIN = (bf16*)(F.ws + WS_OBUF);
    const float* lg2 = (const float*)(F.ws + WS_TAB + TAB_LG2);
    const int lane0 = lane_id();
    const int w = F.wave;
    for (int unit = F.vcu; unit < NB * NH * 2 * 8; unit += F.G) {
        int lane = lane0; asm volatile("" : "+v"(lane));
        const int tid = w * 64 + lane, fr = lane & 15, fq = lane >> 4;
        const int sl = unit & 7, dir = (unit >> 3) & 1, h = (unit >> 4) & 7, b = unit >> 7;
        const float gC = __builtin_amdgcn_exp2f((float)CH * lg2[dir * 8 + h]);
        const int bh = b * NH + h;
        const bf16* kT = KNL; const bf16* kTc = KNC;
        const int prow = tid >> 4, pc = tid & 15;
        float vw[8];
#pragma unroll
        for (int jj = 0; jj < 8; ++jj) { const int j = 8 * pc + jj; vw[jj] = __builtin_amdgcn_exp2f((float)(dir ? j : CH - 1 - j) * lg2[dir * 8 + h]); }
        f32x4 st[2] = {{0.f, 0.f, 0.f, 0.f}, {0.f, 0.f, 0.f, 0.f}};
#define RS_ISSUE(k, R) do { if ((k) < 34) { const bf16* kb_; const bf16* vb_; int ls_; \
            if ((k) < 2) { const int cc_ = dir ? (1 - (k)) : (k); ls_ = LC; kb_ = kTc + (size_t)(b * LC + cc_ * CH) * 1024 + h * DK; vb_ = VTC + (size_t)(bh * DV + 32 * sl) * LC + cc_ * CH; } \
            else { const int n_ = dir ? (33 - (k)) : ((k) - 2); ls_ = SEQ; kb_ = kT + (size_t)(b * SEQ + n_ * CH) * 1024 + h * DK; vb_ = VT + (size_t)(bh * DV + 32 * sl) * SEQ + n_ * CH; } \
            _Pragma("unroll") for (int i_ = 0; i_ < 4; ++i_) R[i_] = *(const v4u*)(kb_ + (size_t)(prow + 32 * i_) * 1024 + pc * 8);     \
            R[4] = *(const v4u*)(vb_ + (size_t)prow * ls_ + pc * 8); } } while (0)
#define RS_STEP(k, R) do { LAS bf16* buf_ = (LAS bf16*)(F.lds + ((k) & 1) * RS_BUF); \
            _Pragma("unroll") for (int i_ = 0; i_ < 4; ++i_) *(LAS v4u*)(buf_ + (prow + 32 * i_) * RS_PITCH + pc * 8) = R[i_]; \
            { const v4u r_ = R[4]; v4u s_; \
              s_.x = cvt_pk_bf16(bflo(r_.x) * vw[0], bfhi(r_.x) * vw[1]); s_.y = cvt_pk_bf16(bflo(r_.y) * vw[2], bfhi(r_.y) * vw[3]); s_.z = cvt_pk_bf16(bflo(r_.z) * vw[4], bfhi(r_.z) * vw[5]); s_.w = cvt_pk_bf16(bflo(r_.w) * vw[6], bfhi(r_.w) * vw[7]); \
              *(LAS v4u*)(buf_ + (128 + prow) * RS_PITCH + pc * 8) = s_; } } while (0)
#define RS_COMP(k) do { const LAS bf16* buf_ = (const LAS bf16*)(F.lds + ((k) & 1) * RS_BUF); \
            const int n_ = (k) < 2 ? -1 : (dir ? (33 - (k)) : ((k) - 2)); \
            if (n_ >= 0) { _Pragma("unroll") for (int et = 0; et < 2; ++et) { v2u o; o.x = cvt_pk_bf16(st[et][0], st[et][1]); o.y = cvt_pk_bf16(st[et][2], st[et][3]); \
                *(v2u*)(SIN + ((((size_t)(bh * 2 + dir) * NCH + n_) * DV + 32 * sl + 16 * et + fr) * DK + 16 * w + 4 * fq)) = o; } } \
            bf16x8 kf_[4];                         \
            { const unsigned ta_ = (unsigned)(size_t)buf_ + (unsigned)((8 * fq + (fr >> 2)) * (RS_PITCH * 2) + (16 * w + 4 * (fr & 3)) * 2); v2u t0_, t1_, t2_, t3_, t4_, t5_, t6_, t7_; \
              asm volatile("ds_read_b64_tr_b16 %0, %8\n\tds_read_b64_tr_b16 %1, %8 offset:1088\n\tds_read_b64_tr_b16 %2, %8 offset:8704\n\tds_read_b64_tr_b16 %3, %8 offset:9792\n\t" \
                           "ds_read_b64_tr_b16 %4, %8 offset:17408\n\tds_read_b64_tr_b16 %5, %8 offset:18496\n\tds_read_b64_tr_b16 %6, %8 offset:26112\n\tds_read_b64_tr_b16 %7, %8 offset:27200\n\ts_waitcnt lgkmcnt(0)" \
                           : "=&v"(t0_), "=&v"(t1_), "=&v"(t2_), "=&v"(t3_), "=&v"(t4_), "=&v"(t5_), "=&v"(t6_), "=&v"(t7_) : "v"(ta_) : "memory"); \
              kf_[0] = __builtin_bit_cast(bf16x8, (v4u){t0_.x, t0_.y, t1_.x, t1_.y}); kf_[1] = __builtin_bit_cast(bf16x8, (v4u){t2_.x, t2_.y, t3_.x, t3_.y}); \
              kf_[2] = __builtin_bit_cast(bf16x8, (v4u){t4_.x, t4_.y, t5_.x, t5_.y}); kf_[3] = __builtin_bit_cast(bf16x8, (v4u){t6_.x, t6_.y, t7_.x, t7_.y}); } \
            _Pragma("unroll") for (int et = 0; et < 2; ++et) { f32x4 kv = {0.f, 0.f, 0.f, 0.f}; \
                _Pragma("unroll") for (int ks = 0; ks < 4; ++ks) { const bf16x8 vf_ = *(const LAS bf16x8*)(buf_ + (128 + 16 * et + fr) * RS_PITCH + 32 * ks + 8 * fq); kv = __builtin_amdgcn_mfma_f32_16x16x32_bf16(kf_[ks], vf_, kv, 0, 0, 0); } \
                st[et] = st[et] * gC + kv; } } while (0)
        v4u RA[5], RB[5], RC[5];
        RS_ISSUE(0, RA); RS_ISSUE(1, RB);
        for (int k = 0; k < 34; k += 3) {
            RS_ISSUE(k + 2, RC);
            RS_STEP(k, RA); __syncthreads(); RS_COMP(k);
            RS_ISSUE(k + 3, RA);
            if (k + 1 < 34) { RS_STEP(k + 1, RB); __syncthreads(); RS_COMP(k + 1); }
            RS_ISSUE(k + 4, RB);
            if (k + 2 < 34) { RS_STEP(k + 2, RC); __syncthreads(); RS_COMP(k + 2); }
        }
        __syncthreads();
#undef RS_ISSUE
#undef RS_STEP
#undef RS_COMP
    }
}

constexpr int RO_PITCH = 136;
constexpr int RO_SLOT = 256 * RO_PITCH * 2;
__device__ __forceinline__ void phase_rout(Frame& F, const int cid) {
    const bf16* Q = (const bf16*)(F.ws + WS_Q);
    const bf16* KN = (const bf16*)(F.ws + WS_K); const bf16* VT = (const bf16*)(F.ws + WS_VT);
    const bf16* SIN = (const bf16*)(F.ws + WS_OBUF);
    bf16* SG = (bf16*)(F.ws + WS_HBUF);
    const float* lg2 = (const float*)(F.ws + WS_TAB + TAB_LG2);
    LAS bf16* SA = (LAS bf16*)F.lds; LAS bf16* SB = (LAS bf16*)(F.lds + RO_SLOT);
    const int lane0 = lane_id();
    const int w = F.wave;
    const bool split13 = (F.G == 256);
    const int ufirst = split13 ? (cid < 128 ? cid : 128 + (cid - 128) * 3) : F.vcu, ucount = split13 ? (cid < 128 ? 1 : 3) : (NB * NH * NCH - 1 - F.vcu) / F.G + 1, ustep = split13 ? 1 : F.G;
    for (int ui = 0; ui < ucount; ++ui) {
        const int unit = ufirst + ui * ustep;
        int lane = lane0; asm volatile("" : "+v"(lane));
        const int tid = w * 64 + lane, fr = lane & 15, fq = lane >> 4;
        const int n = unit & 31, h = (unit >> 5) & 7, b = unit >> 8, bh = b * NH + h;
        const float lgf = lg2[h], lgb = lg2[8 + h];
        const int tok0 = b * SEQ + n * CH;
        const int i = 16 * w + fr;
        const size_t qoff = (size_t)(tok0 + i) * 1024 + h * DK;
        {
            v4u kr[4], vr[8];
#pragma unroll
            for (int it = 0; it < 4; ++it) { const int q = tid + 512 * it, j = q >> 4, pc = q & 15; kr[it] = __builtin_nontemporal_load((const v4u*)(KN + (size_t)(tok0 + j) * 1024 + h * DK + pc * 8)); }
#pragma unroll
            for (int it = 0; it < 8; ++it) { const int q = tid + 512 * it, e = q >> 4, pc = q & 15; vr[it] = __builtin_nontemporal_load((const v4u*)(VT + ((size_t)(bh * DV + e)) * SEQ + n * CH + pc * 8)); }
#pragma unroll
            for (int it = 0; it < 4; ++it) { const int q = tid + 512 * it, j = q >> 4, pc = q & 15; *(LAS v4u*)(SB + j * RO_PITCH + pc * 8) = kr[it]; }
#pragma unroll
            for (int it = 0; it < 8; ++it) { const int q = tid + 512 * it, e = q >> 4, pc = q & 15; *(LAS v4u*)(SA + e * RO_PITCH + pc * 8) = vr[it]; }
        }
        bf16x8 qf[4];
#pragma unroll
        for (int ks = 0; ks < 4; ++ks) qf[ks] = *(const bf16x8*)(Q + qoff + 32 * ks + 8 * fq);
        __syncthreads();
        f32x4 sc[8];
#pragma unroll
        for (int jt = 0; jt < 8; ++jt) {
            f32x4 a = {0.f, 0.f, 0.f, 0.f};
#pragma unroll
            for (int ks = 0; ks < 4; ++ks) { const bf16x8 kf = *(const LAS bf16x8*)(SB + (16 * jt + fr) * RO_PITCH + 32 * ks + 8 * fq); a = __builtin_amdgcn_mfma_f32_16x16x32_bf16(kf, qf[ks], a, 0, 0, 0); }
#pragma unroll
            for (int r = 0; r < 4; ++r) { const int j = 16 * jt + 4 * fq + r, df = i - j; a[r] *= df >= 0 ? __builtin_amdgcn_exp2f((float)df * lgf) : __builtin_amdgcn_exp2f((float)(-df) * lgb); }
            sc[jt] = a;
        }
        f32x4 o[16];
#pragma unroll
        for (int et = 0; et < 16; ++et) o[et] = (f32x4){0.f, 0.f, 0.f, 0.f};
#pragma unroll
        for (int ks = 0; ks < 4; ++ks) {
            v4u pw; pw.x = cvt_pk_bf16(sc[2 * ks][0], sc[2 * ks][1]); pw.y = cvt_pk_bf16(sc[2 * ks][2], sc[2 * ks][3]); pw.z = cvt_pk_bf16(sc[2 * ks + 1][0], sc[2 * ks + 1][1]); pw.w = cvt_pk_bf16(sc[2 * ks + 1][2], sc[2 * ks + 1][3]);
            const bf16x8 pf = __builtin_bit_cast(bf16x8, pw);
#pragma unroll
            for (int et = 0; et < 16; ++et) {
                const LAS bf16* vp = SA + (16 * et + fr) * RO_PITCH + 32 * ks + 4 * fq;
                const v2u lo = *(const LAS v2u*)vp, hi2 = *(const LAS v2u*)(vp + 16);
                v4u vw; vw.x = lo.x; vw.y = lo.y; vw.z = hi2.x; vw.w = hi2.y;
                o[et] = __builtin_amdgcn_mfma_f32_16x16x32_bf16(__builtin_bit_cast(bf16x8, vw), pf, o[et], 0, 0, 0);
            }
        }
        __syncthreads();
        {
            const bf16* sf = SIN + (((size_t)(bh * 2 + 0) * NCH + n) * DV) * DK; const bf16* sb = SIN + (((size_t)(bh * 2 + 1) * NCH + n) * DV) * DK;
            v4u fr_[8], br_[8];
#pragma unroll
            for (int it = 0; it < 8; ++it) { const int q = tid + 512 * it; fr_[it] = __builtin_nontemporal_load((const v4u*)(sf + (size_t)q * 8)); br_[it] = __builtin_nontemporal_load((const v4u*)(sb + (size_t)q * 8)); }
#pragma unroll
            for (int it = 0; it < 8; ++it) { const int q = tid + 512 * it, e = q >> 4, pc = q & 15; *(LAS v4u*)(SA + e * RO_PITCH + pc * 8) = fr_[it]; *(LAS v4u*)(SB + e * RO_PITCH + pc * 8) = br_[it]; }
        }
        bf16x8 qff[4], qbf[4];
        { const float wfq = __builtin_amdgcn_exp2f((float)(i + 1) * lgf), wbq = __builtin_amdgcn_exp2f((float)(CH - i) * lgb);
#pragma unroll
          for (int ks = 0; ks < 4; ++ks) { const v4u qw = __builtin_bit_cast(v4u, qf[ks]); v4u a, b2;
            a.x = cvt_pk_bf16(bflo(qw.x) * wfq, bfhi(qw.x) * wfq); a.y = cvt_pk_bf16(bflo(qw.y) * wfq, bfhi(qw.y) * wfq); a.z = cvt_pk_bf16(bflo(qw.z) * wfq, bfhi(qw.z) * wfq); a.w = cvt_pk_bf16(bflo(qw.w) * wfq, bfhi(qw.w) * wfq);
            b2.x = cvt_pk_bf16(bflo(qw.x) * wbq, bfhi(qw.x) * wbq); b2.y = cvt_pk_bf16(bflo(qw.y) * wbq, bfhi(qw.y) * wbq); b2.z = cvt_pk_bf16(bflo(qw.z) * wbq, bfhi(qw.z) * wbq); b2.w = cvt_pk_bf16(bflo(qw.w) * wbq, bfhi(qw.w) * wbq);
            qff[ks] = __builtin_bit_cast(bf16x8, a); qbf[ks] = __builtin_bit_cast(bf16x8, b2); } }
        __syncthreads();
#pragma unroll
        for (int ks = 0; ks < 4; ++ks)
#pragma unroll
            for (int et = 0; et < 16; ++et) {
                const bf16x8 s1 = *(const LAS bf16x8*)(SA + (16 * et + fr) * RO_PITCH + 32 * ks + 8 * fq), s2 = *(const LAS bf16x8*)(SB + (16 * et + fr) * RO_PITCH + 32 * ks + 8 * fq);
                o[et] = __builtin_amdgcn_mfma_f32_16x16x32_bf16(s1, qff[ks], o[et], 0, 0, 0);
                o[et] = __builtin_amdgcn_mfma_f32_16x16x32_bf16(s2, qbf[ks], o[et], 0, 0, 0);
            }
        float ss = 0.f;
#pragma unroll
        for (int et = 0; et < 16; ++et) ss += (o[et][0] * o[et][0] + o[et][1] * o[et][1]) + (o[et][2] * o[et][2] + o[et][3] * o[et][3]);
        ss += shfl_xor_l(ss, 16, lane); ss += shfl_xor_l(ss, 32, lane);
        const float rinv = 1.0f / sqrtf(ss * (1.0f / DV) + EPS);
        bf16* gp = SG + (size_t)(tok0 + i) * D + h * DV + 4 * fq;
#pragma unroll
        for (int et = 0; et < 16; ++et) { const v2u gg = __builtin_nontemporal_load((const v2u*)(gp + 16 * et));
            v2u ow; ow.x = cvt_pk_bf16(o[et][0] * rinv * bflo(gg.x), o[et][1] * rinv * bfhi(gg.x)); ow.y = cvt_pk_bf16(o[et][2] * rinv * bflo(gg.y), o[et][3] * rinv * bfhi(gg.y));
            *(v2u*)(gp + 16 * et) = ow; }
        __syncthreads();
    }
}

__global__ void __launch_bounds__(NWAVES * 64, 2) fwd_megakernel(Args args) {
    extern __shared__ __attribute__((aligned(16))) unsigned char lds[];
    Frame F;
    F.lds = (LAS unsigned char*)lds;
    F.MISC = (volatile LAS unsigned*)(F.lds + MISC_OFF);
    F.wave = __builtin_amdgcn_readfirstlane((int)threadIdx.x >> 6);
    F.G = gridDim.x; { const int bx = blockIdx.x; F.vcu = (F.G % 8 == 0) ? (bx % 8) * (F.G / 8) + bx / 8 : bx; }
    F.out = kargs()->out; F.ws = kargs()->ws; F.ctl = (unsigned*)(F.ws + WS_CTL);
    for (int u = (int)threadIdx.x; u < (LDS_BYTES - LDSCTL_OFF) / 4; u += NWAVES * 64) ((LAS unsigned*)(F.lds + LDSCTL_OFF))[u] = 0u;
    __syncthreads();
    XcdBarrier bar = xcd_barrier_post(F.ctl + CW_BAR, F.MISC + 8);
    unsigned char* ws = F.ws;
    const int G = F.G, cid = (int)blockIdx.x;
#define GRID_BAR() xcd_barrier(bar)

#ifndef PHM
#define PHM 0xFFFFF
#endif
#define PH(k) ((PHM >> (k)) & 1)
#ifndef REPM
#define REPM 0
#endif
#define NREP(k) (1 + ((REPM >> (k)) & 1))
#if PH(0)
    phase_prologue(F, args, true);
#if NREP(0) > 1
    phase_prologue(F, args, false);
#endif
#endif
    GRID_BAR();
#if PH(1)
    phase_rows<0>(F, args);
    build_modv(F, args);
    s5_tables1(F, args);
#endif
    GRID_BAR();
#if PH(2)
    {
        pg8::GridOrder S; S.init(ws + WS_ABUF, ws + WS_W1T, D, MT / 256, NFF / 256, G, cid);
        EpiSwiGLU E{(bf16*)(ws + WS_HBUF)};
        pg8::gemm_phase(F.lds, D, S, E, F.wave);
    }
    if (G == 256 && cid >= 256 - CV_G1_CUS) conv_range(F, 1, 0, CV_L1_G1, (cid - (256 - CV_G1_CUS)) * NWAVES + F.wave, CV_G1_CUS * NWAVES);
#if NREP(2) > 1
    {
        pg8::GridOrder S; S.init(ws + WS_ABUF, ws + WS_W1T, D, MT / 256, NFF / 256, G, cid);
        EpiSwiGLU E{(bf16*)(ws + WS_HBUF)};
        pg8::gemm_phase(F.lds, D, S, E, F.wave);
    }
#endif
#endif
    GRID_BAR();
#if PH(3)
    {
        Ffn1DownOrder S{(const char*)(ws + WS_HBUF), (const char*)(ws + WS_W2T), G, cid};
        EpiFfn1Down E{(bf16*)(ws + WS_OBUF), (float*)(ws + WS_SLAB)};
        pg8::gemm_phase(F.lds, DFF, S, E, F.wave);
    }
    if (G == 256 && cid >= 256 - CV_G2_CUS) conv_range(F, 1, CV_L1_G1, CV_L1_G1 + CV_L1_G2, (cid - (256 - CV_G2_CUS)) * NWAVES + F.wave, CV_G2_CUS * NWAVES);
#if NREP(3) > 1
    {
        pg8::GridOrder S; S.init(ws + WS_HBUF, ws + WS_W2T, DFF, MT / 256, D / 256, G, cid);
        EpiO16 E{(bf16*)(ws + WS_OBUF), D};
        pg8::gemm_phase(F.lds, DFF, S, E, F.wave);
    }
#endif
#endif
    GRID_BAR();
#if PH(4)
    phase_rows<1>(F, args);
    s5_tables2(F, args);
#endif
    GRID_BAR();
#if PH(5)
    {
        MixOrder S{(const char*)(ws + WS_ABUF), (const char*)(ws + WS_WMT), G, cid};
        EpiMix E{ws};
        pg8::gemm_phase(F.lds, D, S, E, F.wave);
    }
    if (G == 256 && cid >= 256 - CV_G3_CUS) conv_range(F, 2, 0, CV_L2_G3, (cid - (256 - CV_G3_CUS)) * NWAVES + F.wave, CV_G3_CUS * NWAVES);
#if NREP(5) > 1
    {
        MixOrder S{(const char*)(ws + WS_ABUF), (const char*)(ws + WS_WMT), G, cid};
        EpiMix E{ws};
        pg8::gemm_phase(F.lds, D, S, E, F.wave);
    }
#endif
#endif
    GRID_BAR();
#if PH(6)
    phase_rstate(F);
#if NREP(6) > 1
    phase_rstate(F);
#endif
#endif
#if PH(7)
    {
        S5EOrder S{(const char*)(ws + WS_US), (const char*)(ws + WS_S5WE), G, cid};
        EpiS5E E{(bf16*)(ws + WS_S5E)};
        pg8::gemm_phase(F.lds, 256, S, E, F.wave);
    }
#endif
    GRID_BAR();
#if PH(8)
    {
        int tid_ = F.wave * 64 + lane_id(); asm volatile("" : "+v"(tid_));
        for (int bg = cid; bg < NB * 64; bg += G) s5_scan_bg(F, bg, tid_);
        asm volatile("s_waitcnt vmcnt(0)" ::: "memory"); __syncthreads();
        S5YOrder S{(const char*)(ws + WS_US), (const char*)(ws + WS_S5ZH), (const char*)(ws + WS_S5WY1), (const char*)(ws + WS_S5WY2), G, cid};
        EpiS5Y E{(bf16*)(ws + WS_AGLU)};
        pg8::gemm_phase(F.lds, 256, S, E, F.wave);
    }
    phase_rout(F, cid);
#endif
    GRID_BAR();
#if PH(9)
    {
        pg8::GridOrder S; S.init(ws + WS_AGLU, ws + WS_WGT, SW, MX / 256, 2 * D / 256, G, cid);
        EpiGLU E{(const bf16*)(ws + WS_HBUF + 32 * MiB), (bf16*)(ws + WS_Q)};
        pg8::gemm_phase(F.lds, SW, S, E, F.wave);
    }
#if NREP(9) > 1
    {
        pg8::GridOrder S; S.init(ws + WS_AGLU, ws + WS_WGT, SW, MX / 256, 2 * D / 256, G, cid);
        EpiGLU E{(const bf16*)(ws + WS_HBUF + 32 * MiB), (bf16*)(ws + WS_Q)};
        pg8::gemm_phase(F.lds, SW, S, E, F.wave);
    }
#endif
#endif
    GRID_BAR();
#if PH(10)
    {
        pg8::GridOrder S; S.init(ws + WS_HBUF, ws + WS_WPT, D, MX / 256, D / 256, G, cid);
        EpiMerge E{(const bf16*)(ws + WS_HBUF + 64 * MiB), (bf16*)(ws + WS_Q)};
        pg8::gemm_phase(F.lds, D, S, E, F.wave);
    }
#if NREP(10) > 1
    {
        pg8::GridOrder S; S.init(ws + WS_HBUF, ws + WS_WPT, D, MX / 256, D / 256, G, cid);
        EpiMerge E{(const bf16*)(ws + WS_HBUF + 64 * MiB), (bf16*)(ws + WS_Q)};
        pg8::gemm_phase(F.lds, D, S, E, F.wave);
    }
#endif
#endif
    GRID_BAR();
#if PH(11)
    {
        pg8::GridOrder S; S.init(ws + WS_Q, ws + WS_WOT, D, MX / 256, D / 256, G, cid);
        EpiO16 E{(bf16*)(ws + WS_OBUF), D};
        pg8::gemm_phase(F.lds, D, S, E, F.wave);
    }
#if NREP(11) > 1
    {
        pg8::GridOrder S; S.init(ws + WS_Q, ws + WS_WOT, D, MX / 256, D / 256, G, cid);
        EpiO16 E{(bf16*)(ws + WS_OBUF), D};
        pg8::gemm_phase(F.lds, D, S, E, F.wave);
    }
#endif
#endif
    GRID_BAR();
#if PH(12)
    phase_rows<2>(F, args);
#if NREP(12) > 1
    phase_rows<2>(F, args);
#endif
#endif
    GRID_BAR();
#if PH(13)
    {
        pg8::GridOrder S; S.init(ws + WS_ABUF, ws + WS_W3T, D, MX / 256, NFF / 256, G, cid);
        EpiSwiGLU E{(bf16*)(ws + WS_HBUF)};
        pg8::gemm_phase(F.lds, D, S, E, F.wave);
    }
#if NREP(13) > 1
    {
        pg8::GridOrder S; S.init(ws + WS_ABUF, ws + WS_W3T, D, MX / 256, NFF / 256, G, cid);
        EpiSwiGLU E{(bf16*)(ws + WS_HBUF)};
        pg8::gemm_phase(F.lds, D, S, E, F.wave);
    }
#endif
#endif
    GRID_BAR();
#if PH(14)
    {
        pg8::GridOrder S; S.init(ws + WS_HBUF, ws + WS_W4T, DFF, MX / 256, D / 256, G, cid);
        EpiO16 E{(bf16*)(ws + WS_OBUF), D};
        pg8::gemm_phase(F.lds, DFF, S, E, F.wave);
    }
#if NREP(14) > 1
    {
        pg8::GridOrder S; S.init(ws + WS_HBUF, ws + WS_W4T, DFF, MX / 256, D / 256, G, cid);
        EpiO16 E{(bf16*)(ws + WS_OBUF), D};
        pg8::gemm_phase(F.lds, DFF, S, E, F.wave);
    }
#endif
#endif
    GRID_BAR();
#if PH(15)
    phase_rows<3>(F, args);
#if NREP(15) > 1
    phase_rows<3>(F, args);
#endif
#endif
}

extern "C" void kernel_launch(void* const* d_in, const int* in_sizes, int n_in, void* d_out, int out_size, void* d_ws, size_t ws_size, hipStream_t stream) {
    static int grid = 0;
    if (grid == 0) {
        if (n_in != 22 || in_sizes[0] != MX * D || out_size != MX * D || ws_size < WS_END) { fprintf(stderr, "kernel_launch: unexpected problem (n_in %d, in0 %d, out %d, ws %zu, need %zu)\n", n_in, n_in > 0 ? in_sizes[0] : -1, out_size, ws_size, (size_t)WS_END); grid = -1; return; }
        int dev = 0, cus = 0, per_cu = 0;
        if (hipGetDevice(&dev) != hipSuccess || hipDeviceGetAttribute(&cus, hipDeviceAttributeMultiprocessorCount, dev) != hipSuccess) { grid = -1; return; }
        if (hipFuncSetAttribute((const void*)fwd_megakernel, hipFuncAttributeMaxDynamicSharedMemorySize, LDS_BYTES) != hipSuccess) { fprintf(stderr, "kernel_launch: hipFuncSetAttribute failed\n"); grid = -1; return; }
        if (hipOccupancyMaxActiveBlocksPerMultiprocessor(&per_cu, (const void*)fwd_megakernel, NWAVES * 64, LDS_BYTES) != hipSuccess || per_cu < 1) { fprintf(stderr, "kernel_launch: occupancy query says %d blocks per CU\n", per_cu); grid = -1; (void)hipGetLastError(); return; }
        grid = cus;
    }
    if (grid < 0) return;
    if (hipMemsetAsync((char*)d_ws + WS_CTL, 0, CTL_ZERO_BYTES, stream) != hipSuccess) return;
    Args a{};
    for (int i = 0; i < 22; ++i) a.in[i] = (const float*)d_in[i];
    a.out = (float*)d_out; a.ws = (unsigned char*)d_ws;
    void* kargs[] = {&a};
    hipError_t e = hipLaunchCooperativeKernel((const void*)fwd_megakernel, dim3(grid), dim3(NWAVES * 64), kargs, LDS_BYTES, stream);
    if (e != hipSuccess) fprintf(stderr, "kernel_launch: cooperative launch failed: %s (grid %d)\n", hipGetErrorString(e), grid);
}
```

Baseline: 1.781 ms.

## Split grid barriers, fuse final FFN epilogue with residual, prefetch row phases

Several changes land together. Grid barriers are split into arrive and wait halves so table building overlaps barrier latency. The final FFN down-projection epilogue computes row sums of squares with atomics, waits on an in-epilogue barrier, and writes the residual output directly, removing a separate row phase. The row-norm phases are rewritten with software-pipelined nontemporal loads, the GLU GEMM is reordered to avoid a barrier before the merge projection, and weight-conversion work is moved to idle CUs during the SwiGLU phase. The retention scan loop is restructured, and the ada loop is remapped and unrolled. This risks deadlock or ordering bugs from barriers inside the epilogue and dropped grid barriers.

```diff
diff --git a/kernel.hip b/kernel.hip
--- a/kernel.hip
+++ b/kernel.hip
@@ -115,8 +115,49 @@
             xb_add(&bar[XB_XGEN(b.x)], 1u);
             asm volatile("s_waitcnt vmcnt(0)" ::: "memory");
         } else {
+            __builtin_amdgcn_fence(__ATOMIC_ACQUIRE, "agent");
             XB_SPIN(xb_ld(&bar[XB_XGEN(b.x)]) == gen, bar);
+            asm volatile("s_waitcnt vmcnt(0)" ::: "memory");
+        }
+    }
+    __syncthreads();
+}
+
+__device__ __forceinline__ void xcd_barrier_arrive(const XcdBarrier& b) {
+    asm volatile("s_waitcnt vmcnt(0)" ::: "memory");
+    __syncthreads();
+    if (threadIdx.x == 0) {
+        unsigned* bar = b.bar;
+        __builtin_amdgcn_s_waitcnt(0);
+        unsigned nloc = b.st[0], nx = b.st[1];
+        if (nloc == 0u) { xcd_barrier_complete(bar, b.x, nloc, nx); b.st[0] = nloc; b.st[1] = nx; }
+        const unsigned old = xb_add(&bar[XB_XSUB(b.x)], 1u);
+        const unsigned gen = old / nloc;
+        unsigned role = 0u, tg = 0u;
+        if (old + 1u == (gen + 1u) * nloc) {
+            __builtin_amdgcn_fence(__ATOMIC_RELEASE, "agent");
+            asm volatile("s_waitcnt vmcnt(0)" ::: "memory");
+            const unsigned og = xb_add(&bar[XB_TOP], 1u);
+            tg = og / nx; role = 1u;
+            if (og + 1u == (tg + 1u) * nx) { xb_add(&bar[XB_TOPGEN], 1u); role = 2u; }
+        }
+        b.st[2] = gen; b.st[3] = role; b.st[4] = tg;
+    }
+}
+__device__ __forceinline__ void xcd_barrier_wait(const XcdBarrier& b) {
+    asm volatile("s_waitcnt vmcnt(0)" ::: "memory");
+    __syncthreads();
+    if (threadIdx.x == 0) {
+        unsigned* bar = b.bar;
+        const unsigned gen = b.st[2], role = b.st[3], tg = b.st[4];
+        if (role != 0u) {
+            if (role == 1u) XB_SPIN(xb_ld(&bar[XB_TOPGEN]) == tg, bar);
             __builtin_amdgcn_fence(__ATOMIC_ACQUIRE, "agent");
+            xb_add(&bar[XB_XGEN(b.x)], 1u);
+            asm volatile("s_waitcnt vmcnt(0)" ::: "memory");
+        } else {
+            __builtin_amdgcn_fence(__ATOMIC_ACQUIRE, "agent");
+            XB_SPIN(xb_ld(&bar[XB_XGEN(b.x)]) == gen, bar);
             asm volatile("s_waitcnt vmcnt(0)" ::: "memory");
         }
     }
@@ -269,6 +310,65 @@
             }
     }
 };
+struct GluLocalOrder {
+    const char* A; const char* B; pg8::GridOrder T;
+    __device__ __forceinline__ bool next(int i, pg8::Unit& u) const {
+        if (i > 1) return false;
+        pg8::Unit t; if (!T.next(0, t)) return false;
+        const size_t tstep = (size_t)256 * SW * 2;
+        u = pg8::make_unit(A + (size_t)t.pm() * tstep, B + (size_t)(2 * t.pn() + i) * tstep, t.pm(), 2 * t.pn() + i, 0, SW / 64, 0); return true;
+    }
+};
+constexpr size_t CTL_ROWSQ = 524288;
+struct EpiFfn2DownFused {
+    const bf16* stream; float* out; float* rowsq; const float* cfv; XcdBarrier bar;
+    __device__ __forceinline__ void operator()(const Acc& acc, const pg8::Unit& u, int wr, int wc, int fr0, int fq0) const {
+        int fr = fr0, fq = fq0; asm volatile("" : "+v"(fr), "+v"(fq));
+        const int lane = fq * 16 + fr;
+        const int rowb = u.pm() * 256 + wr * 64 + fr;
+#pragma unroll
+        for (int ai = 0; ai < 2; ++ai)
+#pragma unroll
+            for (int m = 0; m < 4; ++m) {
+                float ss = 0.f;
+#pragma unroll
+                for (int bj = 0; bj < 2; ++bj)
+#pragma unroll
+                    for (int n = 0; n < 2; ++n) { const f32x4 a = acc[ai][bj][m][n]; ss += (a[0] * a[0] + a[1] * a[1]) + (a[2] * a[2] + a[3] * a[3]); }
+                ss += shfl_xor_l(ss, 16, lane); ss += shfl_xor_l(ss, 32, lane);
+                if (fq == 0) __hip_atomic_fetch_add(rowsq + rowb + ai * 128 + m * 16, ss, RLX_AGENT);
+            }
+        xcd_barrier(bar);
+        const float* cf = cfv + (size_t)(u.pm() >> 4) * D;
+        f32x4 c0[2], c1[2];
+#pragma unroll
+        for (int bj = 0; bj < 2; ++bj) { const int col0 = u.pn() * 256 + bj * 128 + wc * 32 + 8 * fq; c0[bj] = *(const f32x4*)(cf + col0); c1[bj] = *(const f32x4*)(cf + col0 + 4); }
+#pragma unroll
+        for (int ai = 0; ai < 2; ++ai) {
+            v4u hv[4][2]; float rs[4];
+#pragma unroll
+            for (int m = 0; m < 4; ++m) {
+                const int row = rowb + ai * 128 + m * 16;
+                rs[m] = rowsq[row];
+#pragma unroll
+                for (int bj = 0; bj < 2; ++bj) hv[m][bj] = __builtin_nontemporal_load((const v4u*)(stream + (size_t)row * D + u.pn() * 256 + bj * 128 + wc * 32 + 8 * fq));
+            }
+#pragma unroll
+            for (int m = 0; m < 4; ++m) {
+                const int row = rowb + ai * 128 + m * 16;
+                const float rstd = 1.0f / sqrtf(rs[m] * (1.0f / D) + EPS);
+#pragma unroll
+                for (int bj = 0; bj < 2; ++bj) {
+                    const int col0 = u.pn() * 256 + bj * 128 + wc * 32 + 8 * fq;
+                    const v4u h_ = hv[m][bj];
+                    const f32x4 h0 = {bflo(h_.x), bfhi(h_.x), bflo(h_.y), bfhi(h_.y)}, h1 = {bflo(h_.z), bfhi(h_.z), bflo(h_.w), bfhi(h_.w)};
+                    const f32x4 o0 = h0 + rstd * (c0[bj] * acc[ai][bj][m][0]), o1 = h1 + rstd * (c1[bj] * acc[ai][bj][m][1]);
+                    __builtin_nontemporal_store(o0, (f32x4*)(out + (size_t)row * D + col0)); __builtin_nontemporal_store(o1, (f32x4*)(out + (size_t)row * D + col0 + 4));
+                }
+            }
+        }
+    }
+};
 struct EpiO16 {
     bf16* C; int ldc;
     __device__ __forceinline__ void operator()(const Acc& acc, const pg8::Unit& u, int wr, int wc, int fr0, int fq0) const {
@@ -563,7 +663,8 @@
 constexpr int CV_N0 = CV_I1 + CV_I2, CV_N1 = CV_IM + CV_IG + 2 * CV_IP, CV_N2 = CV_I1 + CV_I2;
 constexpr int CV_G1_CUS = 40, CV_G2_CUS = 192, CV_G3_CUS = 96;
 constexpr int CV_L1_G1 = CV_G1_CUS * NWAVES * 12, CV_L1_G2 = CV_G2_CUS * NWAVES * 7, CV_L2_G3 = CV_G3_CUS * NWAVES * 14;
-static_assert(CV_L1_G1 + CV_L1_G2 <= CV_N1 && CV_L2_G3 <= CV_N2, "conversion split");
+constexpr int CV_G6_CUS = 128;
+static_assert(CV_L1_G1 + CV_L1_G2 <= CV_N1 && CV_L2_G3 <= CV_I1, "conversion split");
 __device__ __forceinline__ void conv_item(unsigned char* ws, int list, int r, LAS float* scr, int lane_) {
     if (list == 0) {
         if (r < CV_I1) { transpose_item<1>(FIN(7), NFF, D, NFF / 32, (bf16*)(ws + WS_W1T), 0, DFF, scr, r, lane_); return; } r -= CV_I1;
@@ -620,12 +721,12 @@
     if (do_ada) {
         float* ADA = (float*)(ws + WS_CTL + CTL_ADA);
         const float* aw = FIN(4);
-        for (int it = gw; it < 16 * 72; it += NGW) {
+        for (int it = (gw >= 128 || NGW < 1280) ? (NGW < 1280 ? gw : gw - 128) : 16 * 72; it < 16 * 72; it += NGW) {
             const int kc = it / 72, cb = it % 72, k0 = kc * 128, col = cb * 256 + 4 * lane_;
             for (int i = lane_; i < 384; i += 64) { const int v = i >> 7, k = i & 127; const float x = v == 0 ? FIN(1)[k0 + k] : (v == 1 ? FIN(1)[D + k0 + k] : FIN(3)[k0 + k]); scr[i] = x / (1.0f + __expf(-x)); }
             LDS_WAIT(); asm volatile("" ::: "memory");
             f32x4 a0 = {0.f, 0.f, 0.f, 0.f}, a1 = a0, a2 = a0;
-#pragma unroll 8
+#pragma unroll 16
             for (int k = 0; k < 128; ++k) { const f32x4 w = __builtin_nontemporal_load((const f32x4*)(aw + (size_t)(k0 + k) * NADA + col)); a0 += w * scr[k]; a1 += w * scr[128 + k]; a2 += w * scr[256 + k]; }
 #pragma unroll
             for (int j = 0; j < 4; ++j) { __hip_atomic_fetch_add(ADA + col + j, a0[j], RLX_AGENT); __hip_atomic_fetch_add(ADA + NADA + col + j, a1[j], RLX_AGENT); __hip_atomic_fetch_add(ADA + 2 * NADA + col + j, a2[j], RLX_AGENT); }
@@ -635,8 +736,8 @@
     {
         const bool tails = (F.G == 256);
         const int b1 = tails ? CV_L1_G1 + CV_L1_G2 : 0, b2 = tails ? CV_L2_G3 : 0;
-        const int n0 = CV_N0, n1 = CV_N1 - b1, n2 = CV_N2 - b2;
-        for (int it = gw; it < n0 + n1 + n2; it += NGW) {
+        const int n0 = CV_N0, n1 = CV_N1 - b1, n2 = (tails ? CV_I1 : CV_N2) - b2;
+        for (int it = NGW - 1 - gw; it < n0 + n1 + n2; it += NGW) {
             if (it < n2) conv_item(ws, 2, b2 + it, scr, lane_);
             else if (it < n2 + n1) conv_item(ws, 1, b1 + it - n2, scr, lane_);
             else conv_item(ws, 0, it - n2 - n1, scr, lane_);
@@ -660,7 +761,7 @@
     }
 }
 template <int MODE>
-__device__ __forceinline__ void phase_rows(Frame& F0, const Args& args) {
+__device__ __forceinline__ void phase_rows_old(Frame& F0, const Args& args) {
     Frame& F = F0; int lane_ = lane_id(); asm volatile("" : "+v"(lane_));
     const int gw = F.vcu * NWAVES + F.wave, NGW = F.G * NWAVES;
     const float* ADA = (const float*)(F.ws + WS_CTL + CTL_ADA);
@@ -672,7 +773,10 @@
     constexpr int ipost = MODE >= 1 ? MODE - 1 : 0, ipre = MODE <= 2 ? MODE : 0;
     int cur_av = -1;
     f32x4 cf[8], gsv[8], shv[8];
-    for (int r = gw; r < nrows; r += NGW) {
+    const bool remap = (MODE == 1 && NGW == 2048);
+    const int nlist = gw < 512 ? 4 : (gw < 1024 ? 5 : 4);
+    for (int ri = 0; remap ? (ri < nlist) : (gw + ri * NGW < nrows); ++ri) {
+        const int r = !remap ? gw + ri * NGW : (ri < 3 ? gw + 2048 * ri : (gw < 512 ? MX + gw : (ri == 3 ? gw + 6144 : gw - 512 + 6144)));
         const int av = r < MX ? (r >> 12) : 2;
         if (av != cur_av) {
             cur_av = av;
@@ -712,7 +816,7 @@
                 } else {
                     bf16* so = (bf16*)(F.ws + WS_STREAM) + (size_t)r * D;
 #pragma unroll
-                    for (int j = 0; j < 8; ++j) { v2u w; w.x = cvt_pk_bf16(h[j][0], h[j][1]); w.y = cvt_pk_bf16(h[j][2], h[j][3]); __builtin_nontemporal_store(w, (v2u*)(so + 256 * j + 4 * lane_));
+                    for (int j = 0; j < 8; ++j) { v2u w; w.x = cvt_pk_bf16(h[j][0], h[j][1]); w.y = cvt_pk_bf16(h[j][2], h[j][3]); *(v2u*)(so + 256 * j + 4 * lane_) = w;
                         h[j] = (f32x4){bflo(w.x), bfhi(w.x), bflo(w.y), bfhi(w.y)}; }
                 }
             }
@@ -726,6 +830,126 @@
             for (int j = 0; j < 8; ++j) { const f32x4 v = (h[j] * rstd) * gsv[j] + shv[j];
                 v2u w; w.x = cvt_pk_bf16(v[0], v[1]); w.y = cvt_pk_bf16(v[2], v[3]);
                 *(v2u*)(A + (size_t)r * D + 256 * j + 4 * lane_) = w; }
+        }
+    }
+}
+
+#ifndef ROWS_PF
+#define ROWS_PF 13
+#endif
+#define RW_LD16NT(dst, ptr) asm volatile("global_load_dwordx4 %0, %1, off nt" : "=v"(dst) : "v"(ptr) : "memory")
+#define RW_LD8NT(dst, ptr) asm volatile("global_load_dwordx2 %0, %1, off nt" : "=v"(dst) : "v"(ptr) : "memory")
+#define RW_WAIT8(n, R) asm volatile("s_waitcnt vmcnt(" #n ")" : "+v"(R[0]), "+v"(R[1]), "+v"(R[2]), "+v"(R[3]), "+v"(R[4]), "+v"(R[5]), "+v"(R[6]), "+v"(R[7]) :: "memory")
+template <int MODE>
+__device__ __forceinline__ void phase_rows(Frame& F0, const Args& args) {
+    Frame& F = F0; int lane_ = lane_id(); asm volatile("" : "+v"(lane_));
+    const int gw = F.vcu * NWAVES + F.wave, NGW = F.G * NWAVES;
+    const float* ADA = (const float*)(F.ws + WS_CTL + CTL_ADA);
+    const float* adab = FIN(5); const float* ng = FIN(6);
+    const float* MV = (const float*)(F.ws + WS_TAB + TAB_MODV);
+    const bf16* O = (const bf16*)(F.ws + WS_OBUF);
+    bf16* A = (bf16*)(F.ws + WS_ABUF);
+    const float* xin = FIN(0); const float* cin = FIN(2);
+    const int nrows = (MODE == 0) ? MT : MX;
+    constexpr int ipost = MODE >= 1 ? MODE - 1 : 0, ipre = MODE <= 2 ? MODE : 0;
+    f32x4 cf[8], gsv[8], shv[8];
+    f32x4 HA[8], HB[8]; v2u hA[8], hB[8], OA[8], OB[8];
+#define RW_ISSUE(r_, HS, hS, OS) do { \
+        if (MODE <= 1) { const float* src_ = (r_) < MX ? xin + (size_t)(r_) * D : cin + (size_t)((r_) - MX) * D; \
+            _Pragma("unroll") for (int j = 0; j < 8; ++j) RW_LD16NT(HS[j], src_ + 256 * j + 4 * lane_); } \
+        else { const bf16* src_ = (const bf16*)(F.ws + WS_STREAM) + (size_t)(r_) * D; \
+            _Pragma("unroll") for (int j = 0; j < 8; ++j) RW_LD8NT(hS[j], src_ + 256 * j + 4 * lane_); } \
+        if (MODE >= 1) { _Pragma("unroll") for (int j = 0; j < 8; ++j) RW_LD8NT(OS[j], O + (size_t)(r_) * D + 256 * j + 4 * lane_); }     \
+    } while (0)
+#define RW_WAIT(FIRST, HS, hS, OS) do { if (FIRST) { if (MODE <= 1) RW_WAIT8(0, HS); else RW_WAIT8(0, hS); if (MODE >= 1) RW_WAIT8(0, OS); } \
+        else if (MODE == 2) { RW_WAIT8(16, hS); RW_WAIT8(16, OS); } \
+        else { if (MODE <= 1) RW_WAIT8(8, HS); else RW_WAIT8(8, hS); if (MODE >= 1) RW_WAIT8(8, OS); } } while (0)
+#define RW_VEC(av) do { \
+        { \
+            _Pragma("unroll") for (int j = 0; j < 8; ++j) { const int c = 256 * j + 4 * lane_; \
+                if (MODE == 0) { const float* ada = ADA + (size_t)av * NADA;       \
+                    shv[j] = *(const f32x4*)(ada + c) + *(const f32x4*)(adab + c); \
+                    gsv[j] = *(const f32x4*)(ng + c) * (*(const f32x4*)(ada + D + c) + *(const f32x4*)(adab + D + c) + 1.0f); } \
+                else { \
+                    cf[j] = *(const f32x4*)(MV + (size_t)((0 * 3 + ipost) * 3 + av) * D + c); \
+                    if (MODE <= 2) { gsv[j] = *(const f32x4*)(MV + (size_t)((1 * 3 + ipre) * 3 + av) * D + c); shv[j] = *(const f32x4*)(MV + (size_t)((2 * 3 + ipre) * 3 + av) * D + c); } } } \
+        } } while (0)
+#define RW_ROW(FIRST, r, HS, hS, OS, ISSUE_NEXT) do { \
+        RW_WAIT(FIRST, HS, hS, OS); \
+        ISSUE_NEXT; \
+        f32x4 h[8]; \
+        if (MODE <= 1) { _Pragma("unroll") for (int j = 0; j < 8; ++j) h[j] = HS[j]; } \
+        else { _Pragma("unroll") for (int j = 0; j < 8; ++j) { const v2u t = hS[j]; h[j] = (f32x4){bflo(t.x), bfhi(t.x), bflo(t.y), bfhi(t.y)}; } } \
+        if (MODE >= 1) { \
+            {                                                    \
+            {                                                    \
+                float ss = 0.f; \
+                _Pragma("unroll") for (int j = 0; j < 8; ++j) { const v2u t = OS[j]; const f32x4 o = {bflo(t.x), bfhi(t.x), bflo(t.y), bfhi(t.y)}; ss += (o[0] * o[0] + o[1] * o[1]) + (o[2] * o[2] + o[3] * o[3]); } \
+                const float rstd = 1.0f / sqrtf(wave_sum(ss, lane_) * (1.0f / D) + EPS); \
+                _Pragma("unroll") for (int j = 0; j < 8; ++j) { const v2u t = OS[j]; const f32x4 o = {bflo(t.x), bfhi(t.x), bflo(t.y), bfhi(t.y)}; h[j] = h[j] + rstd * (cf[j] * o); } \
+            } } \
+            {                                                    \
+                if (MODE == 3) { \
+                    _Pragma("unroll") for (int j = 0; j < 8; ++j) __builtin_nontemporal_store(h[j], (f32x4*)(F.out + (size_t)(r) * D + 256 * j + 4 * lane_)); \
+                } else {                                            \
+                    bf16* so = (bf16*)(F.ws + WS_STREAM) + (size_t)(r) * D; \
+                    _Pragma("unroll") for (int j = 0; j < 8; ++j) { v2u w; w.x = cvt_pk_bf16(h[j][0], h[j][1]); w.y = cvt_pk_bf16(h[j][2], h[j][3]); *(v2u*)(so + 256 * j + 4 * lane_) = w;        \
+                        h[j] = (f32x4){bflo(w.x), bfhi(w.x), bflo(w.y), bfhi(w.y)}; } \
+                } \
+            } \
+        } \
+        if (MODE <= 2) { \
+            float ss = 0.f; \
+            _Pragma("unroll") for (int j = 0; j < 8; ++j) ss += (h[j][0] * h[j][0] + h[j][1] * h[j][1]) + (h[j][2] * h[j][2] + h[j][3] * h[j][3]); \
+            const float rstd = 1.0f / sqrtf(wave_sum(ss, lane_) * (1.0f / D) + EPS); \
+            _Pragma("unroll") for (int j = 0; j < 8; ++j) { const f32x4 v = (h[j] * rstd) * gsv[j] + shv[j]; \
+                v2u w; w.x = cvt_pk_bf16(v[0], v[1]); w.y = cvt_pk_bf16(v[2], v[3]); \
+                *(v2u*)(A + (size_t)(r) * D + 256 * j + 4 * lane_) = w; } \
+        } \
+    } while (0)
+    if (NGW != 2048) { phase_rows_old<MODE>(F0, args); return; }
+    {
+        const int r0 = gw, r1 = gw + 2048, r2 = gw + 4096, r3 = gw + 6144;
+        RW_ISSUE(r0, HA, hA, OA);
+        RW_VEC(0);
+        RW_ROW(true, r0, HA, hA, OA, RW_ISSUE(r1, HB, hB, OB));
+        RW_ROW(false, r1, HB, hB, OB, RW_ISSUE(r2, HA, hA, OA));
+        RW_VEC(1);
+        RW_ROW(false, r2, HA, hA, OA, RW_ISSUE(r3, HB, hB, OB));
+        if (MODE == 0) {
+            const int r4 = gw < MC ? gw + 8192 : r3;
+            RW_ROW(false, r3, HB, hB, OB, RW_ISSUE(r4, HA, hA, OA));
+            RW_WAIT(true, HA, hA, OA);
+            if (gw < MC) { RW_VEC(2); RW_ROW(true, r4, HA, hA, OA, (void)0); }
+        } else {
+            RW_ROW(false, r3, HB, hB, OB, (void)0);
+        }
+    }
+#undef RW_ISSUE
+#undef RW_WAIT
+#undef RW_ROW
+#undef RW_VEC
+    if (MODE == 1) {
+        for (int rc = gw + ((MX - gw + NGW - 1) / NGW) * NGW; rc < MT; rc += NGW) {
+            f32x4 h[8], o[8]; float ss = 0.f;
+#pragma unroll
+            for (int j = 0; j < 8; ++j) { const int c = 256 * j + 4 * lane_;
+                cf[j] = *(const f32x4*)(MV + (size_t)((0 * 3 + ipost) * 3 + 2) * D + c); gsv[j] = *(const f32x4*)(MV + (size_t)((1 * 3 + ipre) * 3 + 2) * D + c); shv[j] = *(const f32x4*)(MV + (size_t)((2 * 3 + ipre) * 3 + 2) * D + c);
+                h[j] = __builtin_nontemporal_load((const f32x4*)(cin + (size_t)(rc - MX) * D + c)); }
+#pragma unroll
+            for (int j = 0; j < 8; ++j) { const float* sl = (const float*)(F.ws + WS_SLAB) + (size_t)(rc - MX) * D + 256 * j + 4 * lane_; f32x4 a = *(const f32x4*)sl;
+#pragma unroll
+                for (int s = 1; s < CTX_SPLIT; ++s) a += *(const f32x4*)(sl + (size_t)s * MC * D);
+                o[j] = a; ss += (a[0] * a[0] + a[1] * a[1]) + (a[2] * a[2] + a[3] * a[3]); }
+            const float rstd = 1.0f / sqrtf(wave_sum(ss, lane_) * (1.0f / D) + EPS);
+            float s2 = 0.f;
+#pragma unroll
+            for (int j = 0; j < 8; ++j) { h[j] = h[j] + rstd * (cf[j] * o[j]); s2 += (h[j][0] * h[j][0] + h[j][1] * h[j][1]) + (h[j][2] * h[j][2] + h[j][3] * h[j][3]); }
+            const float rstd2 = 1.0f / sqrtf(wave_sum(s2, lane_) * (1.0f / D) + EPS);
+#pragma unroll
+            for (int j = 0; j < 8; ++j) { const f32x4 v = (h[j] * rstd2) * gsv[j] + shv[j];
+                v2u w; w.x = cvt_pk_bf16(v[0], v[1]); w.y = cvt_pk_bf16(v[2], v[3]);
+                *(v2u*)(A + (size_t)rc * D + 256 * j + 4 * lane_) = w; }
         }
     }
 }
@@ -737,38 +961,60 @@
     const float* BRF = (const float*)(F.ws + WS_S5BRF);
     const float* cre = FIN(15); const float* cim = FIN(16);
     float* KT = (float*)(F.ws + WS_S5KT); bf16* WE = (bf16*)(F.ws + WS_S5WE); bf16* WY2 = (bf16*)(F.ws + WS_S5WY2);
-    for (int idx = gt; idx < 64 * 2 * 16 * 16 * 4; idx += NT) {
-        const int c4 = idx & 3, c = (idx >> 2) & 15, k = (idx >> 6) & 15, dir = (idx >> 10) & 1, g = idx >> 11, dg = dir * 64 + g;
-        const f32x2* ap = APW + (size_t)(dg * 17 + k) * 64; const float* cr = cre + (dg * 16 + c) * 64; const float* ci = cim + (dg * 16 + c) * 64;
-        const float* br = BRF + (size_t)dg * 64 * 32 + c4 * 8;
-        f32x4 acc = {0.f, 0.f, 0.f, 0.f};
-#pragma unroll 8
-        for (int p = 0; p < 64; ++p) {
-            const f32x2 a = ap[p]; const float Cr = cr[p], Ci = ci[p], Gr = Cr * a[0] - Ci * a[1], Gi = Cr * a[1] + Ci * a[0];
-            const f32x4 b0 = *(const f32x4*)(br + p * 32), b1 = *(const f32x4*)(br + p * 32 + 4);
-            acc[0] += Gr * b0[0] - Gi * b0[1]; acc[1] += Gr * b0[2] - Gi * b0[3]; acc[2] += Gr * b1[0] - Gi * b1[1]; acc[3] += Gr * b1[2] - Gi * b1[3];
-        }
-        *(f32x4*)(KT + ((size_t)((g * 2 + dir) * 16 + k) * 16 + c) * 16 + c4 * 4) = acc;
-    }
-    for (int idx = gt; idx < 64 * 256 * 16; idx += NT) {
-        const int s = idx & 15, r = (idx >> 4) & 255, g = idx >> 12, dir = r >> 7, part = (r >> 6) & 1, p = r & 63, dg = dir * 64 + g;
-        const f32x2 a = APW[(size_t)(dg * 17 + (dir ? s : 15 - s)) * 64 + p]; const float pr = a[0], pi = a[1];
-        const f32x4* b4 = (const f32x4*)(BRF + (size_t)(dg * 64 + p) * 32);
-        float v[16];
-#pragma unroll
-        for (int j = 0; j < 8; ++j) { const f32x4 q = b4[j]; v[2 * j] = part ? (pr * q[1] + pi * q[0]) : (pr * q[0] - pi * q[1]); v[2 * j + 1] = part ? (pr * q[3] + pi * q[2]) : (pr * q[2] - pi * q[3]); }
-        bf16* o = WE + ((size_t)(g * 256 + r)) * 256 + s * 16;
-        v4u w0, w1; w0.x = pk2(v[0], v[1]); w0.y = pk2(v[2], v[3]); w0.z = pk2(v[4], v[5]); w0.w = pk2(v[6], v[7]); w1.x = pk2(v[8], v[9]); w1.y = pk2(v[10], v[11]); w1.z = pk2(v[12], v[13]); w1.w = pk2(v[14], v[15]);
-        *(v4u*)o = w0; *(v4u*)(o + 8) = w1;
-    }
-    for (int idx = gt; idx < 64 * 256 * 32; idx += NT) {
-        const int cb = idx & 31, row = (idx >> 5) & 255, g = idx >> 13, t = row >> 4, c = row & 15, col0 = 8 * cb, dir = col0 >> 7, part = (col0 >> 6) & 1, p0 = col0 & 63, dg = dir * 64 + g;
-        const f32x2* ap = APW + (size_t)(dg * 17 + (dir ? 16 - t : t + 1)) * 64 + p0; const float* cr = cre + (dg * 16 + c) * 64 + p0; const float* ci = cim + (dg * 16 + c) * 64 + p0;
-        float v[8];
-#pragma unroll
-        for (int j = 0; j < 8; ++j) { const f32x2 a = ap[j]; const float Cr = cr[j], Ci = ci[j]; v[j] = part ? -(Cr * a[1] + Ci * a[0]) : (Cr * a[0] - Ci * a[1]); }
-        v4u w; w.x = pk2(v[0], v[1]); w.y = pk2(v[2], v[3]); w.z = pk2(v[4], v[5]); w.w = pk2(v[6], v[7]);
-        *(v4u*)(WY2 + ((size_t)(g * 256 + row)) * 256 + col0) = w;
+    {
+        const int fr = lane_ & 15, fq = lane_ >> 4, gwv = F.vcu * NWAVES + F.wave;
+        for (int tile = gwv; tile < 64 * 2 * 16; tile += F.G * NWAVES) {
+            const int k = tile & 15, dir = (tile >> 4) & 1, g = tile >> 5, dg = dir * 64 + g;
+            const f32x2* ap = APW + (size_t)(dg * 17 + k) * 64; const float* cr = cre + (dg * 16 + fr) * 64; const float* ci = cim + (dg * 16 + fr) * 64;
+            const float* br = BRF + (size_t)dg * 64 * 32 + 2 * fr;
+            f32x4 acc = {0.f, 0.f, 0.f, 0.f};
+            f32x2 bbv[16], av[16]; float crv[16], civ[16];
+#pragma unroll
+            for (int s4 = 0; s4 < 16; ++s4) { const int p = 4 * s4 + fq;
+                bbv[s4] = *(const f32x2*)(br + p * 32); av[s4] = ap[p]; crv[s4] = cr[p]; civ[s4] = ci[p]; }
+#pragma unroll
+            for (int s4 = 0; s4 < 16; ++s4) {
+                const float Gr = crv[s4] * av[s4][0] - civ[s4] * av[s4][1], Gi = crv[s4] * av[s4][1] + civ[s4] * av[s4][0];
+                acc = __builtin_amdgcn_mfma_f32_16x16x4f32(bbv[s4][0], Gr, acc, 0, 0, 0);
+                acc = __builtin_amdgcn_mfma_f32_16x16x4f32(-bbv[s4][1], Gi, acc, 0, 0, 0);
+            }
+            *(f32x4*)(KT + ((size_t)((g * 2 + dir) * 16 + k) * 16 + fr) * 16 + 4 * fq) = acc;
+        }
+    }
+    for (int base = gt; base < 64 * 256 * 16; base += 2 * NT) {
+        f32x2 a_[2]; f32x4 q_[2][8]; int idx_[2];
+#pragma unroll
+        for (int u = 0; u < 2; ++u) { const int idx = (base + u * NT < 64 * 256 * 16) ? base + u * NT : base; idx_[u] = idx;
+            const int s = idx & 15, r = (idx >> 4) & 255, g = idx >> 12, dir = r >> 7, p = r & 63, dg = dir * 64 + g;
+            a_[u] = APW[(size_t)(dg * 17 + (dir ? s : 15 - s)) * 64 + p];
+            const f32x4* b4 = (const f32x4*)(BRF + (size_t)(dg * 64 + p) * 32);
+#pragma unroll
+            for (int j = 0; j < 8; ++j) q_[u][j] = b4[j]; }
+#pragma unroll
+        for (int u = 0; u < 2; ++u) { const int idx = idx_[u]; const int s = idx & 15, r = (idx >> 4) & 255, g = idx >> 12, part = (r >> 6) & 1; const float pr = a_[u][0], pi = a_[u][1];
+            float v[16];
+#pragma unroll
+            for (int j = 0; j < 8; ++j) { const f32x4 q = q_[u][j]; v[2 * j] = part ? (pr * q[1] + pi * q[0]) : (pr * q[0] - pi * q[1]); v[2 * j + 1] = part ? (pr * q[3] + pi * q[2]) : (pr * q[2] - pi * q[3]); }
+            bf16* o = WE + ((size_t)(g * 256 + r)) * 256 + s * 16;
+            v4u w0, w1; w0.x = pk2(v[0], v[1]); w0.y = pk2(v[2], v[3]); w0.z = pk2(v[4], v[5]); w0.w = pk2(v[6], v[7]); w1.x = pk2(v[8], v[9]); w1.y = pk2(v[10], v[11]); w1.z = pk2(v[12], v[13]); w1.w = pk2(v[14], v[15]);
+            *(v4u*)o = w0; *(v4u*)(o + 8) = w1; }
+    }
+    for (int base = gt; base < 64 * 256 * 32; base += 4 * NT) {
+        f32x4 a_[4][4], cr_[4][2], ci_[4][2]; int idx_[4];
+#pragma unroll
+        for (int u = 0; u < 4; ++u) { const int idx = (base + u * NT < 64 * 256 * 32) ? base + u * NT : base; idx_[u] = idx;
+            const int cb = idx & 31, row = (idx >> 5) & 255, g = idx >> 13, t = row >> 4, c = row & 15, col0 = 8 * cb, dir = col0 >> 7, p0 = col0 & 63, dg = dir * 64 + g;
+            const f32x2* ap = APW + (size_t)(dg * 17 + (dir ? 16 - t : t + 1)) * 64 + p0; const float* cr = cre + (dg * 16 + c) * 64 + p0; const float* ci = cim + (dg * 16 + c) * 64 + p0;
+#pragma unroll
+            for (int j = 0; j < 4; ++j) a_[u][j] = *(const f32x4*)(ap + 2 * j);
+            cr_[u][0] = *(const f32x4*)cr; cr_[u][1] = *(const f32x4*)(cr + 4); ci_[u][0] = *(const f32x4*)ci; ci_[u][1] = *(const f32x4*)(ci + 4); }
+#pragma unroll
+        for (int u = 0; u < 4; ++u) { const int idx = idx_[u]; const int cb = idx & 31, row = (idx >> 5) & 255, g = idx >> 13, col0 = 8 * cb, part = (col0 >> 6) & 1;
+            float v[8];
+#pragma unroll
+            for (int j = 0; j < 8; ++j) { const float ar = a_[u][j >> 1][2 * (j & 1)], ai = a_[u][j >> 1][2 * (j & 1) + 1], Cr = cr_[u][j >> 2][j & 3], Ci = ci_[u][j >> 2][j & 3]; v[j] = part ? -(Cr * ai + Ci * ar) : (Cr * ar - Ci * ai); }
+            v4u w; w.x = pk2(v[0], v[1]); w.y = pk2(v[2], v[3]); w.z = pk2(v[4], v[5]); w.w = pk2(v[6], v[7]);
+            *(v4u*)(WY2 + ((size_t)(g * 256 + row)) * 256 + col0) = w; }
     }
 }
 __device__ __forceinline__ void s5_tables2(Frame& F, const Args& args) {
@@ -906,19 +1152,21 @@
 #pragma unroll
         for (int jj = 0; jj < 8; ++jj) { const int j = 8 * pc + jj; vw[jj] = __builtin_amdgcn_exp2f((float)(dir ? j : CH - 1 - j) * lg2[dir * 8 + h]); }
         f32x4 st[2] = {{0.f, 0.f, 0.f, 0.f}, {0.f, 0.f, 0.f, 0.f}};
-#define RS_ISSUE(k, R) do { if ((k) < 34) { const bf16* kb_; const bf16* vb_; int ls_; \
-            if ((k) < 2) { const int cc_ = dir ? (1 - (k)) : (k); ls_ = LC; kb_ = kTc + (size_t)(b * LC + cc_ * CH) * 1024 + h * DK; vb_ = VTC + (size_t)(bh * DV + 32 * sl) * LC + cc_ * CH; } \
-            else { const int n_ = dir ? (33 - (k)) : ((k) - 2); ls_ = SEQ; kb_ = kT + (size_t)(b * SEQ + n_ * CH) * 1024 + h * DK; vb_ = VT + (size_t)(bh * DV + 32 * sl) * SEQ + n_ * CH; } \
+#define RS_ISSUE(k, R) do { const int kk_ = (k) < 34 ? (k) : 33; const bool cx_ = kk_ < 2;        \
+            const int cc_ = dir ? (1 - kk_) : kk_, n_ = dir ? (33 - kk_) : (kk_ - 2); \
+            const bf16* kb_ = cx_ ? kTc + (size_t)(b * LC + cc_ * CH) * 1024 + h * DK : kT + (size_t)(b * SEQ + n_ * CH) * 1024 + h * DK; \
+            const bf16* vb_ = cx_ ? VTC + (size_t)(bh * DV + 32 * sl) * LC + cc_ * CH : VT + (size_t)(bh * DV + 32 * sl) * SEQ + n_ * CH; \
+            const int ls_ = cx_ ? LC : SEQ; \
             _Pragma("unroll") for (int i_ = 0; i_ < 4; ++i_) R[i_] = *(const v4u*)(kb_ + (size_t)(prow + 32 * i_) * 1024 + pc * 8);     \
-            R[4] = *(const v4u*)(vb_ + (size_t)prow * ls_ + pc * 8); } } while (0)
+            R[4] = *(const v4u*)(vb_ + (size_t)prow * ls_ + pc * 8); } while (0)
 #define RS_STEP(k, R) do { LAS bf16* buf_ = (LAS bf16*)(F.lds + ((k) & 1) * RS_BUF); \
             _Pragma("unroll") for (int i_ = 0; i_ < 4; ++i_) *(LAS v4u*)(buf_ + (prow + 32 * i_) * RS_PITCH + pc * 8) = R[i_]; \
-            { const v4u r_ = R[4]; v4u s_; \
+            { v4u r_ = R[4]; v4u s_; asm volatile("" : "+v"(r_.x), "+v"(r_.y), "+v"(r_.z), "+v"(r_.w));       \
               s_.x = cvt_pk_bf16(bflo(r_.x) * vw[0], bfhi(r_.x) * vw[1]); s_.y = cvt_pk_bf16(bflo(r_.y) * vw[2], bfhi(r_.y) * vw[3]); s_.z = cvt_pk_bf16(bflo(r_.z) * vw[4], bfhi(r_.z) * vw[5]); s_.w = cvt_pk_bf16(bflo(r_.w) * vw[6], bfhi(r_.w) * vw[7]); \
               *(LAS v4u*)(buf_ + (128 + prow) * RS_PITCH + pc * 8) = s_; } } while (0)
-#define RS_COMP(k) do { const LAS bf16* buf_ = (const LAS bf16*)(F.lds + ((k) & 1) * RS_BUF); \
-            const int n_ = (k) < 2 ? -1 : (dir ? (33 - (k)) : ((k) - 2)); \
-            if (n_ >= 0) { _Pragma("unroll") for (int et = 0; et < 2; ++et) { v2u o; o.x = cvt_pk_bf16(st[et][0], st[et][1]); o.y = cvt_pk_bf16(st[et][2], st[et][3]); \
+#define RS_COMP(k, ST) do { const LAS bf16* buf_ = (const LAS bf16*)(F.lds + ((k) & 1) * RS_BUF); \
+            const int n_ = dir ? (33 - (k)) : ((k) - 2); \
+            if (ST) { _Pragma("unroll") for (int et = 0; et < 2; ++et) { v2u o; o.x = cvt_pk_bf16(st[et][0], st[et][1]); o.y = cvt_pk_bf16(st[et][2], st[et][3]); \
                 *(v2u*)(SIN + ((((size_t)(bh * 2 + dir) * NCH + n_) * DV + 32 * sl + 16 * et + fr) * DK + 16 * w + 4 * fq)) = o; } } \
             bf16x8 kf_[4];                         \
             { const unsigned ta_ = (unsigned)(size_t)buf_ + (unsigned)((8 * fq + (fr >> 2)) * (RS_PITCH * 2) + (16 * w + 4 * (fr & 3)) * 2); v2u t0_, t1_, t2_, t3_, t4_, t5_, t6_, t7_; \
@@ -931,15 +1179,16 @@
                 _Pragma("unroll") for (int ks = 0; ks < 4; ++ks) { const bf16x8 vf_ = *(const LAS bf16x8*)(buf_ + (128 + 16 * et + fr) * RS_PITCH + 32 * ks + 8 * fq); kv = __builtin_amdgcn_mfma_f32_16x16x32_bf16(kf_[ks], vf_, kv, 0, 0, 0); } \
                 st[et] = st[et] * gC + kv; } } while (0)
         v4u RA[5], RB[5], RC[5];
-        RS_ISSUE(0, RA); RS_ISSUE(1, RB);
-        for (int k = 0; k < 34; k += 3) {
-            RS_ISSUE(k + 2, RC);
-            RS_STEP(k, RA); __syncthreads(); RS_COMP(k);
-            RS_ISSUE(k + 3, RA);
-            if (k + 1 < 34) { RS_STEP(k + 1, RB); __syncthreads(); RS_COMP(k + 1); }
-            RS_ISSUE(k + 4, RB);
-            if (k + 2 < 34) { RS_STEP(k + 2, RC); __syncthreads(); RS_COMP(k + 2); }
-        }
+        RS_ISSUE(0, RA); RS_ISSUE(1, RB); RS_ISSUE(2, RC);
+        RS_STEP(0, RA); __syncthreads(); RS_ISSUE(3, RA); RS_COMP(0, false);
+        RS_STEP(1, RB); __syncthreads(); RS_ISSUE(4, RB); RS_COMP(1, false);
+        for (int k = 2; k < 32; k += 3) {
+            RS_STEP(k, RC); __syncthreads(); RS_ISSUE(k + 3, RC); RS_COMP(k, true);
+            RS_STEP(k + 1, RA); __syncthreads(); RS_ISSUE(k + 4, RA); RS_COMP(k + 1, true);
+            RS_STEP(k + 2, RB); __syncthreads(); RS_ISSUE(k + 5, RB); RS_COMP(k + 2, true);
+        }
+        RS_STEP(32, RC); __syncthreads(); RS_COMP(32, true);
+        RS_STEP(33, RA); __syncthreads(); RS_COMP(33, true);
         __syncthreads();
 #undef RS_ISSUE
 #undef RS_STEP
@@ -1079,11 +1328,18 @@
 #endif
     GRID_BAR();
 #if PH(1)
+#if (ROWS_PF >> 0) & 1
     phase_rows<0>(F, args);
+#else
+    phase_rows_old<0>(F, args);
+#endif
+#endif
+    xcd_barrier_arrive(bar);
+#if PH(1)
     build_modv(F, args);
     s5_tables1(F, args);
 #endif
-    GRID_BAR();
+    xcd_barrier_wait(bar);
 #if PH(2)
     {
         pg8::GridOrder S; S.init(ws + WS_ABUF, ws + WS_W1T, D, MT / 256, NFF / 256, G, cid);
@@ -1117,10 +1373,17 @@
 #endif
     GRID_BAR();
 #if PH(4)
+#if (ROWS_PF >> 1) & 1
     phase_rows<1>(F, args);
+#else
+    phase_rows_old<1>(F, args);
+#endif
+#endif
+    xcd_barrier_arrive(bar);
+#if PH(4)
     s5_tables2(F, args);
 #endif
-    GRID_BAR();
+    xcd_barrier_wait(bar);
 #if PH(5)
     {
         MixOrder S{(const char*)(ws + WS_ABUF), (const char*)(ws + WS_WMT), G, cid};
@@ -1164,7 +1427,11 @@
 #endif
     GRID_BAR();
 #if PH(9)
-    {
+    if (G == 256) {
+        GluLocalOrder S; S.A = (const char*)(ws + WS_AGLU); S.B = (const char*)(ws + WS_WGT); S.T.init(ws + WS_HBUF, ws + WS_WPT, D, MX / 256, D / 256, G, cid);
+        EpiGLU E{(const bf16*)(ws + WS_HBUF + 32 * MiB), (bf16*)(ws + WS_Q)};
+        pg8::gemm_phase(F.lds, SW, S, E, F.wave);
+    } else {
         pg8::GridOrder S; S.init(ws + WS_AGLU, ws + WS_WGT, SW, MX / 256, 2 * D / 256, G, cid);
         EpiGLU E{(const bf16*)(ws + WS_HBUF + 32 * MiB), (bf16*)(ws + WS_Q)};
         pg8::gemm_phase(F.lds, SW, S, E, F.wave);
@@ -1177,7 +1444,7 @@
     }
 #endif
 #endif
-    GRID_BAR();
+    if (G != 256) GRID_BAR();
 #if PH(10)
     {
         pg8::GridOrder S; S.init(ws + WS_HBUF, ws + WS_WPT, D, MX / 256, D / 256, G, cid);
@@ -1209,9 +1476,17 @@
 #endif
     GRID_BAR();
 #if PH(12)
+#if (ROWS_PF >> 2) & 1
     phase_rows<2>(F, args);
+#else
+    phase_rows_old<2>(F, args);
+#endif
 #if NREP(12) > 1
+#if (ROWS_PF >> 2) & 1
     phase_rows<2>(F, args);
+#else
+    phase_rows_old<2>(F, args);
+#endif
 #endif
 #endif
     GRID_BAR();
@@ -1221,6 +1496,7 @@
         EpiSwiGLU E{(bf16*)(ws + WS_HBUF)};
         pg8::gemm_phase(F.lds, D, S, E, F.wave);
     }
+    if (G == 256 && cid >= 256 - CV_G6_CUS) conv_range(F, 2, CV_I1, CV_N2, (cid - (256 - CV_G6_CUS)) * NWAVES + F.wave, CV_G6_CUS * NWAVES);
 #if NREP(13) > 1
     {
         pg8::GridOrder S; S.init(ws + WS_ABUF, ws + WS_W3T, D, MX / 256, NFF / 256, G, cid);
@@ -1230,27 +1506,19 @@
 #endif
 #endif
     GRID_BAR();
-#if PH(14)
-    {
+    if (G == 256) {
         pg8::GridOrder S; S.init(ws + WS_HBUF, ws + WS_W4T, DFF, MX / 256, D / 256, G, cid);
-        EpiO16 E{(bf16*)(ws + WS_OBUF), D};
+        EpiFfn2DownFused E{(const bf16*)(ws + WS_STREAM), F.out, (float*)(ws + WS_CTL + CTL_ROWSQ), (const float*)(ws + WS_TAB + TAB_MODV) + (size_t)((0 * 3 + 2) * 3) * D, bar};
         pg8::gemm_phase(F.lds, DFF, S, E, F.wave);
-    }
-#if NREP(14) > 1
-    {
-        pg8::GridOrder S; S.init(ws + WS_HBUF, ws + WS_W4T, DFF, MX / 256, D / 256, G, cid);
-        EpiO16 E{(bf16*)(ws + WS_OBUF), D};
-        pg8::gemm_phase(F.lds, DFF, S, E, F.wave);
-    }
-#endif
-#endif
-    GRID_BAR();
-#if PH(15)
-    phase_rows<3>(F, args);
-#if NREP(15) > 1
-    phase_rows<3>(F, args);
-#endif
-#endif
+    } else {
+        {
+            pg8::GridOrder S; S.init(ws + WS_HBUF, ws + WS_W4T, DFF, MX / 256, D / 256, G, cid);
+            EpiO16 E{(bf16*)(ws + WS_OBUF), D};
+            pg8::gemm_phase(F.lds, DFF, S, E, F.wave);
+        }
+        GRID_BAR();
+        phase_rows_old<3>(F, args);
+    }
 }
 
 extern "C" void kernel_launch(void* const* d_in, const int* in_sizes, int n_in, void* d_out, int out_size, void* d_ws, size_t ws_size, hipStream_t stream) {
```

After: 1.732 ms. 1.03x faster.
